# Kernel tuning notes

Hardware: AMD Instinct MI355X
Metric: run time of the kernel (lower is better)

The kernel has to match this reference:

```python
"""Hybrid autoregressive decoder trunk of DEPTH post-norm (DeepNorm) layers.

Even layers: stick-breaking attention heads and multi-head latent attention (MLA) heads run as
parallel head groups (one combined input projection, outputs concatenated, one output projection).
Odd layers: short gated convolution mixer y = W_out(B * conv3(C * (W_in x))).
Every layer: macaron pair of half-step SwiGLU FFNs, one before and one after the token mixer.
Each sub-layer: x <- LayerNorm(alpha * x + sublayer(x)), alpha = (2*DEPTH)^(1/4).

Input  x: (BATCH, SEQ, D_MODEL) float32
Output  : (BATCH, SEQ, D_MODEL)
"""
import jax, jax.numpy as jnp
from jax import lax

D_MODEL = 1024
BATCH = 4
SEQ = 8192
DEPTH = 4

Q_BLOCK = 128
SB_HEADS = 8
SB_HEAD_DIM = 64
MLA_HEADS = 8
MLA_NOPE_DIM = 64
MLA_ROPE_DIM = 32
MLA_V_DIM = 64
MLA_Q_RANK = 768
MLA_KV_RANK = 256
ROPE_THETA = 10000.0
CONV_WIDTH = D_MODEL
CONV_K = 3
D_FF = 2816
LN_EPS = 1e-5
RMS_EPS = 1e-6
DEEPNORM_ALPHA = (2 * DEPTH) ** 0.25
DEEPNORM_BETA = (8 * DEPTH) ** -0.25
N_EVEN = (DEPTH + 1) // 2
N_ODD = DEPTH // 2
SB_WIDTH = SB_HEADS * SB_HEAD_DIM
MLA_WIDTH = MLA_HEADS * MLA_V_DIM
MIX_IN_SPLITS = (SB_WIDTH, 2 * SB_WIDTH, 3 * SB_WIDTH,
                 3 * SB_WIDTH + MLA_Q_RANK, 3 * SB_WIDTH + MLA_Q_RANK + MLA_KV_RANK)
MIX_IN_WIDTH = 3 * SB_WIDTH + MLA_Q_RANK + MLA_KV_RANK + MLA_ROPE_DIM


def layer_norm(x, g, b):
    xf = x.astype(jnp.float32)
    mu = jnp.mean(xf, -1, keepdims=True)
    var = jnp.mean(jnp.square(xf - mu), -1, keepdims=True)
    y = (xf - mu) * lax.rsqrt(var + LN_EPS) * g.astype(jnp.float32) + b.astype(jnp.float32)
    return y.astype(x.dtype)


def rms_norm(x, g):
    xf = x.astype(jnp.float32)
    y = xf * lax.rsqrt(jnp.mean(xf * xf, -1, keepdims=True) + RMS_EPS) * g.astype(jnp.float32)
    return y.astype(x.dtype)


def swiglu(x, w_gate, w_up, w_down):
    return (jax.nn.silu(x @ w_gate) * (x @ w_up)) @ w_down


def rope_tables(seq, dtype):
    inv_freq = ROPE_THETA ** (-jnp.arange(0, MLA_ROPE_DIM, 2, dtype=jnp.float32) / MLA_ROPE_DIM)
    ang = jnp.arange(seq, dtype=jnp.float32)[:, None] * inv_freq[None, :]
    return jnp.cos(ang).astype(dtype), jnp.sin(ang).astype(dtype)


def apply_rope(x, cos, sin):
    half = x.shape[-1] // 2
    x1, x2 = x[..., :half], x[..., half:]
    return jnp.concatenate([x1 * cos - x2 * sin, x2 * cos + x1 * sin], axis=-1)


def to_blocks(t):
    b, s = t.shape[:2]
    return t.reshape(b, s // Q_BLOCK, Q_BLOCK, *t.shape[2:]).swapaxes(0, 1)


def from_blocks(t):
    nb, b, qb = t.shape[:3]
    return t.swapaxes(0, 1).reshape(b, nb * qb, *t.shape[3:])


def stick_breaking_attention(q, k, v):
    """q, k, v: (B, S, H, d). Strictly causal stick-breaking attention, no positional encoding.
    A[t,s] = beta[t,s] * prod_{s<j<t} (1 - beta[t,j]), beta = sigmoid(q_t.k_s / sqrt(d))."""
    seq, d = q.shape[1], q.shape[-1]
    scale = d ** -0.5
    key_pos = jnp.arange(seq)

    def one_block(args):
        qb, blk = args
        q_pos = blk * Q_BLOCK + jnp.arange(Q_BLOCK)
        z = jnp.einsum('bqhd,bkhd->bhqk', qb, k, preferred_element_type=jnp.float32) * scale
        past = key_pos[None, :] < q_pos[:, None]
        log_beta = jax.nn.log_sigmoid(z)
        log_not = jnp.where(past, log_beta - z, 0.0)
        later = lax.cumsum(log_not, axis=3, reverse=True) - log_not
        w = jnp.where(past, jnp.exp(log_beta + later), 0.0)
        return jnp.einsum('bhqk,bkhd->bqhd', w.astype(v.dtype), v)

    out = lax.map(one_block, (to_blocks(q), jnp.arange(seq // Q_BLOCK)))
    return from_blocks(out)


def mla_attention(q_nope, q_rope, k_nope, k_rope, v):
    """q_nope, k_nope: (B,S,H,dn); q_rope: (B,S,H,dr); k_rope: (B,S,dr) shared by all heads;
    v: (B,S,H,dv). Causal softmax attention (self included)."""
    seq = q_nope.shape[1]
    scale = (MLA_NOPE_DIM + MLA_ROPE_DIM) ** -0.5
    key_pos = jnp.arange(seq)

    def one_block(args):
        qn, qr, blk = args
        q_pos = blk * Q_BLOCK + jnp.arange(Q_BLOCK)
        s = (jnp.einsum('bqhd,bkhd->bhqk', qn, k_nope, preferred_element_type=jnp.float32)
             + jnp.einsum('bqhr,bkr->bhqk', qr, k_rope, preferred_element_type=jnp.float32)) * scale
        s = jnp.where(key_pos[None, :] <= q_pos[:, None], s, -jnp.inf)
        p = jax.nn.softmax(s, axis=-1)
        return jnp.einsum('bhqk,bkhd->bqhd', p.astype(v.dtype), v)

    out = lax.map(one_block, (to_blocks(q_nope), to_blocks(q_rope), jnp.arange(seq // Q_BLOCK)))
    return from_blocks(out)


def attention_group_mixer(x, w_in, q_norm_g, w_uq, kv_norm_g, w_ukv, w_out, cos, sin):
    """Parallel head groups: stick-breaking (8 heads) | MLA (8 heads). x: (B,S,D)."""
    b, s, _ = x.shape
    q_sb, k_sb, v_sb, c_q, c_kv, k_rope = jnp.split(x @ w_in, MIX_IN_SPLITS, axis=-1)
    sb_shape = (b, s, SB_HEADS, SB_HEAD_DIM)
    out_sb = stick_breaking_attention(q_sb.reshape(sb_shape), k_sb.reshape(sb_shape),
                                      v_sb.reshape(sb_shape)).reshape(b, s, SB_WIDTH)
    q = (rms_norm(c_q, q_norm_g) @ w_uq).reshape(b, s, MLA_HEADS, MLA_NOPE_DIM + MLA_ROPE_DIM)
    q_nope = q[..., :MLA_NOPE_DIM]
    q_rope = apply_rope(q[..., MLA_NOPE_DIM:], cos[:, None, :], sin[:, None, :])
    kv = (rms_norm(c_kv, kv_norm_g) @ w_ukv).reshape(b, s, MLA_HEADS, MLA_NOPE_DIM + MLA_V_DIM)
    k_nope, v = kv[..., :MLA_NOPE_DIM], kv[..., MLA_NOPE_DIM:]
    k_rope = apply_rope(k_rope, cos, sin)
    out_mla = mla_attention(q_nope, q_rope, k_nope, k_rope, v).reshape(b, s, MLA_WIDTH)
    return jnp.concatenate([out_sb, out_mla], axis=-1) @ w_out


def short_conv_mixer(x, w_in, conv_w, w_out):
    """y = W_out(B * conv3(C * h)), [B, C, h] = x W_in; causal depthwise width-3 conv."""
    gate_b, gate_c, h = jnp.split(x @ w_in, 3, axis=-1)
    u = gate_c * h
    conv = lax.conv_general_dilated(
        u, conv_w[:, None, :], window_strides=(1,), padding=[(CONV_K - 1, 0)],
        dimension_numbers=('NWC', 'WIO', 'NWC'), feature_group_count=CONV_WIDTH)
    return (gate_b * conv) @ w_out


def _dense(key, shape, fan_in, scale=1.0):
    return jax.random.normal(key, shape, jnp.float32) * (scale * fan_in ** -0.5)


def setup_inputs(seed: int = 0) -> dict:
    key = jax.random.key(seed)
    ks = jax.random.split(key, 16)
    n = lambda k, shape: jax.random.normal(k, shape, jnp.float32)
    mix_out_in = SB_WIDTH + MLA_WIDTH
    return {
        "x": n(ks[0], (BATCH, SEQ, D_MODEL)),
        "ln_g": 1.0 + 0.02 * n(ks[1], (DEPTH, 3, D_MODEL)),
        "ln_b": 0.02 * n(ks[2], (DEPTH, 3, D_MODEL)),
        "ffn_w_gate": _dense(ks[3], (DEPTH, 2, D_MODEL, D_FF), D_MODEL),
        "ffn_w_up": _dense(ks[4], (DEPTH, 2, D_MODEL, D_FF), D_MODEL),
        "ffn_w_down": _dense(ks[5], (DEPTH, 2, D_FF, D_MODEL), D_FF, DEEPNORM_BETA),
        "mix_w_in": _dense(ks[6], (N_EVEN, D_MODEL, MIX_IN_WIDTH), D_MODEL),
        "mla_q_norm_g": 1.0 + 0.02 * n(ks[7], (N_EVEN, MLA_Q_RANK)),
        "mla_w_uq": _dense(ks[8], (N_EVEN, MLA_Q_RANK, MLA_HEADS * (MLA_NOPE_DIM + MLA_ROPE_DIM)), MLA_Q_RANK),
        "mla_kv_norm_g": 1.0 + 0.02 * n(ks[9], (N_EVEN, MLA_KV_RANK)),
        "mla_w_ukv": _dense(ks[10], (N_EVEN, MLA_KV_RANK, MLA_HEADS * (MLA_NOPE_DIM + MLA_V_DIM)), MLA_KV_RANK),
        "mix_w_out": _dense(ks[11], (N_EVEN, mix_out_in, D_MODEL), mix_out_in, DEEPNORM_BETA),
        "conv_w_in": _dense(ks[12], (N_ODD, D_MODEL, 3 * CONV_WIDTH), D_MODEL),
        "conv_w": _dense(ks[13], (N_ODD, CONV_K, CONV_WIDTH), CONV_K),
        "conv_w_out": _dense(ks[14], (N_ODD, CONV_WIDTH, D_MODEL), CONV_WIDTH, DEEPNORM_BETA),
    }


def reference(x, ln_g, ln_b, ffn_w_gate, ffn_w_up, ffn_w_down, mix_w_in, mla_q_norm_g, mla_w_uq,
              mla_kv_norm_g, mla_w_ukv, mix_w_out, conv_w_in, conv_w, conv_w_out):
    cos, sin = rope_tables(x.shape[1], x.dtype)
    for layer in range(DEPTH):
        j = layer // 2
        f1 = swiglu(x, ffn_w_gate[layer, 0], ffn_w_up[layer, 0], ffn_w_down[layer, 0])
        x = layer_norm(DEEPNORM_ALPHA * x + 0.5 * f1, ln_g[layer, 0], ln_b[layer, 0])
        if layer % 2 == 0:
            m = attention_group_mixer(x, mix_w_in[j], mla_q_norm_g[j], mla_w_uq[j], mla_kv_norm_g[j],
                                      mla_w_ukv[j], mix_w_out[j], cos, sin)
        else:
            m = short_conv_mixer(x, conv_w_in[j], conv_w[j], conv_w_out[j])
        x = layer_norm(DEEPNORM_ALPHA * x + m, ln_g[layer, 1], ln_b[layer, 1])
        f2 = swiglu(x, ffn_w_gate[layer, 1], ffn_w_up[layer, 1], ffn_w_down[layer, 1])
        x = layer_norm(DEEPNORM_ALPHA * x + 0.5 * f2, ln_g[layer, 2], ln_b[layer, 2])
    return x
```

## Files before the change

### kernel.hip

```cpp
#include <hip/hip_runtime.h>
#include <hip/hip_cooperative_groups.h>
#include <cstdio>
#include <cstdint>
#include <cmath>
namespace cg = cooperative_groups;
__device__ __forceinline__ int fresh_lane() { int x; asm volatile("v_mbcnt_lo_u32_b32 %0, -1, 0\n\tv_mbcnt_hi_u32_b32 %0, -1, %0" : "=v"(x)); return x; }
namespace pg8 {
#define PG8_LAS __attribute__((address_space(3)))
typedef unsigned short bf16_t;
typedef short bf16x8 __attribute__((ext_vector_type(8)));
typedef float f32x4 __attribute__((ext_vector_type(4)));
typedef unsigned u32x4 __attribute__((ext_vector_type(4)));
constexpr int BM = 256, BK = 64, HALF = 128, HTB = HALF * BK * 2  , STAGE_BYTES = 8 * HTB, NXCD = 8, WGM = 8;

__host__ __device__ __forceinline__ int lds_byte(int r, int c) { const int st = (r >> 4) * 2 + (c >> 5), rr = r & 15, cc = c & 31, ob = rr * 64 + cc * 2; return st * 1024 + (ob ^ (((ob >> 9) & 1) << 5)); }
__host__ __device__ __forceinline__ void stage_rc(int b, int& R, int& C) { const int st = b / 1024, sb = b % 1024, swz = sb ^ (((sb >> 9) & 1) << 5); R = (st >> 1) * 16 + swz / 64; C = (st & 1) * 32 + (swz % 64) / 2; }
__host__ __device__ __forceinline__ int perm32(int rho) { const int n = rho >> 4, i = rho & 15; return 8 * (i >> 2) + 4 * n + (i & 3); }

struct Unit { int pm, pn; };
struct Gemm { const bf16_t* A; const bf16_t* Bt; int M, N, K; };

struct StaticOrder {
    int nM, nN, nwg, G, c;
    __host__ __device__ void init(int M, int N, int G_, int c_) { nM = M / BM; nN = N / BM; nwg = nM * nN; G = G_; c = c_; }
    __host__ __device__ bool next(int i, Unit& u) const {
        const long L = (long)i * G + c; if (L >= nwg) return false;
        int wgid = (int)L; { const int q = nwg / NXCD, r = nwg % NXCD, xcd = wgid % NXCD, off = wgid / NXCD; wgid = (xcd < r ? xcd * (q + 1) : r * (q + 1) + (xcd - r) * q) + off; }
        const int nig = WGM * nN, gid = wgid / nig, fm = gid * WGM, gsz = (nM - fm) < WGM ? (nM - fm) : WGM;
        u.pm = fm + ((wgid % nig) % gsz); u.pn = (wgid % nig) / gsz; return true;
    }
    __device__ __forceinline__ void a_ready(const Unit&) const {}
    __device__ __forceinline__ void done(const Unit&) const {}
};

__device__ __forceinline__ unsigned cvt_pk_bf16(float lo, float hi) { unsigned r; asm volatile("v_cvt_pk_bf16_f32 %0, %1, %2" : "=v"(r) : "v"(lo), "v"(hi)); return r; }
typedef unsigned u32x2 __attribute__((ext_vector_type(2)));
typedef float f32x2 __attribute__((ext_vector_type(2)));
__device__ __forceinline__ u32x4 pack8(const f32x4 v0, const f32x4 v1) { u32x4 w; w.x = cvt_pk_bf16(v0[0], v0[1]); w.y = cvt_pk_bf16(v0[2], v0[3]); w.z = cvt_pk_bf16(v1[0], v1[1]); w.w = cvt_pk_bf16(v1[2], v1[3]); return w; }
__device__ __forceinline__ f32x4 shfl32(const f32x4 v) { f32x4 p; p[0] = __shfl_xor(v[0], 32); p[1] = __shfl_xor(v[1], 32); p[2] = __shfl_xor(v[2], 32); p[3] = __shfl_xor(v[3], 32); return p; }
__device__ __forceinline__ f32x4 rope4(const f32x4 v, const float* cosT, const float* sinT, int pos, int fq, int n) {
    const f32x4 p = shfl32(v); const int i0 = (8 * fq + 4 * n) & 15;
    const f32x4 c = *(const f32x4*)(cosT + pos * 16 + i0), s = *(const f32x4*)(sinT + pos * 16 + i0);
    return fq < 2 ? v * c - p * s : v * c + p * s;
}
struct EpiSwiGLU { static constexpr bool PERM = true, AFTER_DRAIN = false, HAS_INIT = false; bf16_t* O; int ldc;
    __device__ __forceinline__ void operator()(const f32x4 (&acc)[2][2][4][2], const Unit& u, int wr, int wc, int fr, int fq) const {
        const int row0 = u.pm * BM + wr * 64 + fr, col0 = u.pn * HALF + wc * 32 + 8 * fq;
#pragma unroll
        for (int ai = 0; ai < 2; ++ai)
#pragma unroll
            for (int m = 0; m < 4; ++m) { bf16_t* rowp = O + (size_t)(row0 + ai * HALF + m * 16) * ldc + col0; f32x4 h[2];
#pragma unroll
                for (int n = 0; n < 2; ++n) { const f32x4 g = acc[ai][0][m][n], up = acc[ai][1][m][n];
#pragma unroll
                    for (int e = 0; e < 4; ++e) h[n][e] = g[e] * __builtin_amdgcn_rcpf(1.0f + __builtin_amdgcn_exp2f(-1.4426950408889634f * g[e])) * up[e]; }
                *(u32x4*)rowp = pack8(h[0], h[1]); }
    }
};
struct EpiResid { static constexpr bool PERM = false, AFTER_DRAIN = false, HAS_INIT = true; const float* base; float* out; const float* st; const float *g, *b; float s;
    __device__ __forceinline__ void init(f32x4 (&acc)[2][2][4][2], const Unit& u, int wr, int wc, int fr, int fq) const {
        const int row0 = u.pm * BM + wr * 64 + fr, col0 = u.pn * BM + wc * 32 + 4 * fq; const float as = 1.681792830507429f / s;
        const unsigned o0 = ((unsigned)row0 * 1024u + (unsigned)col0) * 4u;
        f32x4 gv[2][2], bv[2][2]; float mu8[8], rs8[8];
        if (st) {
#pragma unroll
            for (int it = 0; it < 8; ++it) { const int r = row0 + (it >> 2) * HALF + (it & 3) * 16; const f32x2 ms = *(const f32x2*)((const char*)st + (unsigned)r * 8u); mu8[it] = ms[0]; rs8[it] = ms[1]; }
#pragma unroll
            for (int bj = 0; bj < 2; ++bj)
#pragma unroll
                for (int n = 0; n < 2; ++n) { gv[bj][n] = *(const f32x4*)(g + col0 + bj * HALF + n * 16) * as; bv[bj][n] = *(const f32x4*)(b + col0 + bj * HALF + n * 16) * as; }
        }
#pragma unroll
        for (int ai = 0; ai < 2; ++ai) {
#pragma unroll
            for (int m = 0; m < 4; ++m)
#pragma unroll
                for (int bj = 0; bj < 2; ++bj)
#pragma unroll
                    for (int n = 0; n < 2; ++n) acc[ai][bj][m][n] = *(const f32x4*)((const char*)base + (o0 + (unsigned)((ai * HALF + m * 16) * 4096 + (bj * HALF + n * 16) * 4)));
#pragma unroll
            for (int m = 0; m < 4; ++m)
#pragma unroll
                for (int bj = 0; bj < 2; ++bj)
#pragma unroll
                    for (int n = 0; n < 2; ++n) { if (st) acc[ai][bj][m][n] = (acc[ai][bj][m][n] - mu8[ai * 4 + m]) * rs8[ai * 4 + m] * gv[bj][n] + bv[bj][n]; else acc[ai][bj][m][n] *= as; }
            asm volatile("" ::: "memory");
        }
    }
    __device__ __forceinline__ void operator()(const f32x4 (&acc)[2][2][4][2], const Unit& u, int wr, int wc, int fr, int fq) const {
        const int row0 = u.pm * BM + wr * 64 + fr, col0 = u.pn * BM + wc * 32 + 4 * fq;
#pragma unroll
        for (int ai = 0; ai < 2; ++ai)
#pragma unroll
            for (int m = 0; m < 4; ++m) { const size_t off = (size_t)(row0 + ai * HALF + m * 16) * 1024 + col0;
#pragma unroll
                for (int bj = 0; bj < 2; ++bj)
#pragma unroll
                    for (int n = 0; n < 2; ++n) *(f32x4*)(out + off + bj * HALF + n * 16) = acc[ai][bj][m][n] * s; }
    }
};
struct EpiMixIn { static constexpr bool PERM = true, AFTER_DRAIN = false, HAS_INIT = false;
    bf16_t *sb, *cq, *ckv, *kr; float *ssq_q, *ssq_kv; const float *cosT, *sinT; float qscale;
    __device__ __forceinline__ void operator()(const f32x4 (&acc)[2][2][4][2], const Unit& u, int wr, int wc, int fr, int fq) const {
        const int pn = u.pn, row0 = u.pm * BM + wr * 64 + fr;
        if (pn <= 9) {
            bf16_t* base; int ldc, colt; float sc = 1.f; float* ssq = nullptr;
            if (pn < 6) { base = sb; ldc = 1536; colt = pn * 256; if (pn < 2) sc = qscale; }
            else if (pn < 9) { base = cq; ldc = 768; colt = (pn - 6) * 256; ssq = ssq_q; }
            else { base = ckv; ldc = 256; colt = 0; ssq = ssq_kv; }
            const int col0 = colt + wc * 32 + 8 * fq;
#pragma unroll
            for (int ai = 0; ai < 2; ++ai)
#pragma unroll
                for (int m = 0; m < 4; ++m) { const int r = row0 + ai * HALF + m * 16; bf16_t* rowp = base + (size_t)r * ldc + col0; float ss = 0.f;
#pragma unroll
                    for (int bj = 0; bj < 2; ++bj) { const f32x4 v0 = acc[ai][bj][m][0] * sc, v1 = acc[ai][bj][m][1] * sc;
                        ss += (v0[0] * v0[0] + v0[1] * v0[1]) + (v0[2] * v0[2] + v0[3] * v0[3]) + (v1[0] * v1[0] + v1[1] * v1[1]) + (v1[2] * v1[2] + v1[3] * v1[3]);
                        *(u32x4*)(rowp + bj * HALF) = pack8(v0, v1); }
                    if (ssq) { ss += __shfl_xor(ss, 16); ss += __shfl_xor(ss, 32); if (fq == 0) atomicAdd(ssq + r, ss); } }
        } else if (wc == 0) {
#pragma unroll
            for (int ai = 0; ai < 2; ++ai)
#pragma unroll
                for (int m = 0; m < 4; ++m) { const int r = row0 + ai * HALF + m * 16, pos = r & 8191;
                    const f32x4 v0 = rope4(acc[ai][0][m][0], cosT, sinT, pos, fq, 0), v1 = rope4(acc[ai][0][m][1], cosT, sinT, pos, fq, 1);
                    *(u32x4*)(kr + (size_t)r * 32 + 8 * fq) = pack8(v0, v1); }
        }
    }
};
struct EpiQ { static constexpr bool PERM = true, AFTER_DRAIN = false, HAS_INIT = false; bf16_t* Q; const float* ssq; const float *cosT, *sinT; float c2;
    __device__ __forceinline__ void operator()(const f32x4 (&acc)[2][2][4][2], const Unit& u, int wr, int wc, int fr, int fq) const {
        const int row0 = u.pm * BM + wr * 64 + fr, col0 = u.pn * BM + wc * 32 + 8 * fq;
#pragma unroll
        for (int ai = 0; ai < 2; ++ai)
#pragma unroll
            for (int m = 0; m < 4; ++m) { const int r = row0 + ai * HALF + m * 16, pos = r & 8191; const float rs = c2 / sqrtf(ssq[r] * (1.0f / 768.0f) + 1e-6f);
#pragma unroll
                for (int bj = 0; bj < 2; ++bj) { const int G = 8 * u.pn + 4 * bj + wc; f32x4 v0 = acc[ai][bj][m][0] * rs, v1 = acc[ai][bj][m][1] * rs;
                    if (G % 3 == 2) { v0 = rope4(v0, cosT, sinT, pos, fq, 0); v1 = rope4(v1, cosT, sinT, pos, fq, 1); }
                    *(u32x4*)(Q + (size_t)r * 768 + col0 + bj * HALF) = pack8(v0, v1); } }
    }
};
struct EpiKV { static constexpr bool PERM = true, AFTER_DRAIN = false, HAS_INIT = false; bf16_t* KV; const float* ssq;
    __device__ __forceinline__ void operator()(const f32x4 (&acc)[2][2][4][2], const Unit& u, int wr, int wc, int fr, int fq) const {
        const int row0 = u.pm * BM + wr * 64 + fr, col0 = u.pn * BM + wc * 32 + 8 * fq;
#pragma unroll
        for (int ai = 0; ai < 2; ++ai)
#pragma unroll
            for (int m = 0; m < 4; ++m) { const int r = row0 + ai * HALF + m * 16; const float rs = 1.0f / sqrtf(ssq[r] * (1.0f / 256.0f) + 1e-6f);
#pragma unroll
                for (int bj = 0; bj < 2; ++bj) *(u32x4*)(KV + (size_t)r * 1024 + col0 + bj * HALF) = pack8(acc[ai][bj][m][0] * rs, acc[ai][bj][m][1] * rs); }
    }
};
struct EpiConvIn { static constexpr bool PERM = true, AFTER_DRAIN = false, HAS_INIT = false; bf16_t *U, *GB;
    __device__ __forceinline__ void operator()(const f32x4 (&acc)[2][2][4][2], const Unit& u, int wr, int wc, int fr, int fq) const {
        const int row0 = u.pm * BM + wr * 64 + fr, pn = u.pn;
#pragma unroll
        for (int ai = 0; ai < 2; ++ai)
#pragma unroll
            for (int m = 0; m < 4; ++m) { const size_t r = (size_t)(row0 + ai * HALF + m * 16);
                if (pn < 8) *(u32x4*)(U + r * 1024 + pn * HALF + wc * 32 + 8 * fq) = pack8(acc[ai][0][m][0] * acc[ai][1][m][0], acc[ai][0][m][1] * acc[ai][1][m][1]);
                else {
#pragma unroll
                    for (int bj = 0; bj < 2; ++bj) *(u32x4*)(GB + r * 1024 + (pn - 8) * BM + bj * HALF + wc * 32 + 8 * fq) = pack8(acc[ai][bj][m][0], acc[ai][bj][m][1]); } }
    }
};
template <class Epi, class Sched, bool ALIGN_EPI = false, bool SP2 = false>
__device__ __forceinline__ void gemm_phase(PG8_LAS unsigned char* lds, const Gemm g, const Sched& S, const Epi& E, const int wave_s) {
    const int lane = fresh_lane(), wid = wave_s, tid = wid * 64 + lane, wr = wid >> 2, wc = wid & 3, fr = lane & 15, fq = lane >> 4;
    const int K = g.K, nt = K / BK;
    unsigned voffA[2], voffB[2];
#pragma unroll
    for (int i = 0; i < 2; ++i) { int R, C; stage_rc(tid * 16 + i * 8192, R, C); const int Rb = Epi::PERM ? ((R & ~31) + perm32(R & 31)) : R;
        voffA[i] = (unsigned)(R * K + C) * 2u; voffB[i] = (unsigned)(Rb * K + C) * 2u; }
    const size_t kstep = (size_t)(BK * 2);
    const size_t hstep = (size_t)HALF * K * 2;
    const size_t tstep = 2 * hstep;
    const unsigned ldsw = (unsigned)wid * 1024u;
    const int aoff = lds_byte(wr * 64 + fr, fq * 8), boff = lds_byte(wc * 32 + fr, fq * 8);
#define PG8_SA(b, h) (((b) * 2 + (h)) * HTB)
#define PG8_SB(b, h) ((4 + (b) * 2 + (h)) * HTB)
#define PG8_STAGE(bufoff, gbase, voff) do { _Pragma("unroll") for (int _i = 0; _i < 2; ++_i) \
        __builtin_amdgcn_global_load_lds((const unsigned*)((const char*)(gbase) + (voff)[_i]), (PG8_LAS unsigned*)(lds + (bufoff) + ldsw + _i * 8192), 16, 0, 0); } while (0)
#define PG8_LDA(dst, b, h) do { _Pragma("unroll") for (int m = 0; m < 4; ++m) _Pragma("unroll") for (int k = 0; k < 2; ++k) dst[m][k] = *(const PG8_LAS bf16x8*)(lds + PG8_SA(b, h) + aoff + m * 2048 + k * 1024); } while (0)
#define PG8_LDB(dst, b, h) do { _Pragma("unroll") for (int n = 0; n < 2; ++n) _Pragma("unroll") for (int k = 0; k < 2; ++k) dst[n][k] = *(const PG8_LAS bf16x8*)(lds + PG8_SB(b, h) + boff + n * 2048 + k * 1024); } while (0)
#define PG8_MMA(ai, bj, At, Bt) do { __builtin_amdgcn_s_setprio(1); _Pragma("unroll") for (int m = 0; m < 4; ++m) _Pragma("unroll") for (int n = 0; n < 2; ++n) _Pragma("unroll") for (int k = 0; k < 2; ++k) \
        acc[ai][bj][m][n] = __builtin_amdgcn_mfma_f32_16x16x32_bf16(Bt[n][k], At[m][k], acc[ai][bj][m][n], 0, 0, 0); __builtin_amdgcn_s_setprio(0); } while (0)
#define PG8_WAIT_V(n) asm volatile("s_waitcnt vmcnt(" #n ")" ::: "memory")
#define PG8_WAIT_L(n) asm volatile("s_waitcnt lgkmcnt(" #n ")" ::: "memory")
#define PG8_BAR __builtin_amdgcn_s_barrier()
#define PG8_SCHED __builtin_amdgcn_sched_barrier(0)
    Unit cur, nxt; int ui = 0;
    if (!S.next(0, cur)) return;
    f32x4 acc[2][2][4][2];
    if constexpr (Epi::HAS_INIT) E.init(acc, cur, wr, wc, fr, fq); else {
#pragma unroll
    for (int a = 0; a < 2; ++a)
#pragma unroll
        for (int b = 0; b < 2; ++b)
#pragma unroll
            for (int m = 0; m < 4; ++m)
#pragma unroll
                for (int n = 0; n < 2; ++n) acc[a][b][m][n] = (f32x4){0.f, 0.f, 0.f, 0.f}; }
    bf16x8 At[4][2], B0[2][2], B1[2][2];
    const char* cA = (const char*)g.A + (size_t)cur.pm * tstep; const char* cB = (const char*)g.Bt + (size_t)cur.pn * tstep;
    S.a_ready(cur);
    if constexpr (SP2) {
        PG8_STAGE(PG8_SB(0, 0), cB, voffB); PG8_STAGE(PG8_SB(0, 1), cB + hstep, voffB); PG8_STAGE(PG8_SA(0, 0), cA, voffA); PG8_STAGE(PG8_SA(0, 1), cA + hstep, voffA);
        if (wr == 1) PG8_BAR;
        PG8_WAIT_V(2); PG8_BAR;
        PG8_STAGE(PG8_SB(1, 0), cB + kstep, voffB); PG8_STAGE(PG8_SA(1, 0), cA + kstep, voffA); PG8_STAGE(PG8_SB(1, 1), cB + hstep + kstep, voffB);
        PG8_WAIT_V(6); PG8_BAR;
    } else {
        PG8_STAGE(PG8_SB(0, 0), cB, voffB); PG8_STAGE(PG8_SA(0, 0), cA, voffA); PG8_STAGE(PG8_SB(0, 1), cB + hstep, voffB); PG8_STAGE(PG8_SA(0, 1), cA + hstep, voffA);
        if (wr == 1) PG8_BAR;
        PG8_WAIT_V(4); PG8_BAR;
        PG8_STAGE(PG8_SB(1, 0), cB + kstep, voffB); PG8_STAGE(PG8_SA(1, 0), cA + kstep, voffA); PG8_STAGE(PG8_SB(1, 1), cB + hstep + kstep, voffB);
        PG8_WAIT_V(6); PG8_BAR;
    }
    for (;;) {
        const bool has_next = S.next(ui + 1, nxt);
        const char* nA = has_next ? (const char*)g.A + (size_t)nxt.pm * tstep : cA; const char* nB = has_next ? (const char*)g.Bt + (size_t)nxt.pn * tstep : cB;
        for (int t = 0; t < nt; t += 2) {
            const bool last = (t == nt - 2);
            const char* a1 = cA + (size_t)(t + 1) * kstep;
            const char* a2 = last ? nA : cA + (size_t)(t + 2) * kstep; const char* b2 = last ? nB : cB + (size_t)(t + 2) * kstep;
            const char* a3 = a2 + kstep; const char* b3 = b2 + kstep;
            if (last && has_next) S.a_ready(nxt);
            if constexpr (SP2) {
            PG8_LDB(B0, 0, 0); PG8_LDB(B1, 0, 1); PG8_SCHED; PG8_LDA(At, 0, 0); PG8_STAGE(PG8_SA(1, 1), a1 + hstep, voffA);
            PG8_WAIT_V(8); PG8_WAIT_L(0); PG8_BAR; PG8_MMA(0, 0, At, B0); PG8_MMA(0, 1, At, B1); PG8_BAR; PG8_SCHED;
            PG8_LDA(At, 0, 1); PG8_STAGE(PG8_SB(0, 0), b2, voffB); PG8_STAGE(PG8_SB(0, 1), b2 + hstep, voffB); PG8_STAGE(PG8_SA(0, 0), a2, voffA);
            PG8_WAIT_V(8); PG8_WAIT_L(0); PG8_BAR; PG8_MMA(1, 0, At, B0); PG8_MMA(1, 1, At, B1); PG8_BAR; PG8_SCHED;
            PG8_LDB(B0, 1, 0); PG8_LDB(B1, 1, 1); PG8_SCHED; PG8_LDA(At, 1, 0); PG8_STAGE(PG8_SA(0, 1), a2 + hstep, voffA);
            PG8_WAIT_V(8); PG8_WAIT_L(0); PG8_BAR; PG8_MMA(0, 0, At, B0); PG8_MMA(0, 1, At, B1); PG8_BAR; PG8_SCHED;
            PG8_LDA(At, 1, 1); PG8_STAGE(PG8_SB(1, 0), b3, voffB); PG8_STAGE(PG8_SB(1, 1), b3 + hstep, voffB); PG8_STAGE(PG8_SA(1, 0), a3, voffA);
            PG8_WAIT_V(8); PG8_WAIT_L(0); PG8_BAR; PG8_MMA(1, 0, At, B0); PG8_MMA(1, 1, At, B1); PG8_BAR; PG8_SCHED;
            } else {
            PG8_LDB(B0, 0, 0); PG8_SCHED; PG8_LDA(At, 0, 0); PG8_STAGE(PG8_SA(1, 1), a1 + hstep, voffA);
            PG8_WAIT_L(8); PG8_BAR; PG8_WAIT_L(0); PG8_MMA(0, 0, At, B0); PG8_BAR; PG8_SCHED;
            PG8_LDB(B1, 0, 1); PG8_STAGE(PG8_SB(0, 0), b2, voffB);
            PG8_BAR; PG8_WAIT_L(0); PG8_MMA(0, 1, At, B1); PG8_BAR;
            PG8_LDA(At, 0, 1); PG8_STAGE(PG8_SA(0, 0), a2, voffA);
            PG8_BAR; PG8_WAIT_L(0); PG8_MMA(1, 0, At, B0); PG8_BAR; PG8_SCHED;
            PG8_STAGE(PG8_SB(0, 1), b2 + hstep, voffB);
            PG8_WAIT_V(6); PG8_BAR; PG8_MMA(1, 1, At, B1); PG8_BAR;
            PG8_LDB(B0, 1, 0); PG8_SCHED; PG8_LDA(At, 1, 0); PG8_STAGE(PG8_SA(0, 1), a2 + hstep, voffA);
            PG8_WAIT_L(8); PG8_BAR; PG8_WAIT_L(0); PG8_MMA(0, 0, At, B0); PG8_BAR; PG8_SCHED;
            PG8_LDB(B1, 1, 1); PG8_STAGE(PG8_SB(1, 0), b3, voffB);
            PG8_BAR; PG8_WAIT_L(0); PG8_MMA(0, 1, At, B1); PG8_BAR;
            PG8_LDA(At, 1, 1); PG8_STAGE(PG8_SA(1, 0), a3, voffA);
            PG8_BAR; PG8_WAIT_L(0); PG8_MMA(1, 0, At, B0); PG8_BAR; PG8_SCHED;
            PG8_STAGE(PG8_SB(1, 1), b3 + hstep, voffB);
            PG8_WAIT_V(6); PG8_BAR; PG8_MMA(1, 1, At, B1); PG8_BAR;
            }
        }
        if constexpr (ALIGN_EPI) { if (wr == 0) PG8_BAR; }
        if constexpr (!Epi::AFTER_DRAIN) { E(acc, cur, wr, wc, fr, fq); S.done(cur); }
        if (!has_next) break;
        if constexpr (Epi::HAS_INIT) E.init(acc, nxt, wr, wc, fr, fq); else {
#pragma unroll
        for (int a = 0; a < 2; ++a)
#pragma unroll
            for (int b = 0; b < 2; ++b)
#pragma unroll
                for (int m = 0; m < 4; ++m)
#pragma unroll
                    for (int n = 0; n < 2; ++n) acc[a][b][m][n] = (f32x4){0.f, 0.f, 0.f, 0.f}; }
        cur = nxt; cA = nA; cB = nB; ++ui;
        if constexpr (ALIGN_EPI) { if (wr == 1) PG8_BAR; }
    }
    PG8_WAIT_V(0);
    if constexpr (!ALIGN_EPI) { if (wr == 0) PG8_BAR; }
    PG8_BAR;
    if constexpr (Epi::AFTER_DRAIN) { E.fused(acc, cur, wr, wc, fr, fq, lds, wid, lane); S.done(cur); }
#undef PG8_SA
#undef PG8_SB
#undef PG8_STAGE
#undef PG8_LDA
#undef PG8_LDB
#undef PG8_MMA
#undef PG8_WAIT_V
#undef PG8_WAIT_L
#undef PG8_BAR
#undef PG8_SCHED
}
}
#ifndef PG8_SP2
#define PG8_SP2 true
#endif
#ifndef PG8_ALIGN
#define PG8_ALIGN true
#endif
#define LAS __attribute__((address_space(3)))
typedef unsigned short bf16_t;
typedef short bf16x8 __attribute__((ext_vector_type(8)));
typedef short s16x4 __attribute__((ext_vector_type(4)));
typedef float f32x4 __attribute__((ext_vector_type(4)));
typedef float f32x16 __attribute__((ext_vector_type(16)));
typedef unsigned u32x4 __attribute__((ext_vector_type(4)));
typedef unsigned u32x2 __attribute__((ext_vector_type(2)));
typedef float f32x2_t __attribute__((ext_vector_type(2))); typedef __bf16 bf16x2_t __attribute__((ext_vector_type(2)));
__device__ __forceinline__ unsigned cvtpk(float lo, float hi) { f32x2_t v = {lo, hi}; bf16x2_t b = __builtin_convertvector(v, bf16x2_t); return __builtin_bit_cast(unsigned, b); }
__device__ __forceinline__ s16x4 vtr(const LAS unsigned char* p) { return __builtin_bit_cast(s16x4, __builtin_amdgcn_ds_read_tr16_b64_v4i16((LAS s16x4*)p)); }
__device__ __forceinline__ int crow(int r, int hi) { return (r & 3) + 8 * (r >> 2) + 4 * hi; }
__device__ __forceinline__ bf16x8 packp(const f32x16& p, int b) { u32x4 w; w.x = cvtpk(p[b], p[b + 1]); w.y = cvtpk(p[b + 2], p[b + 3]); w.z = cvtpk(p[b + 4], p[b + 5]); w.w = cvtpk(p[b + 6], p[b + 7]); return __builtin_bit_cast(bf16x8, w); }
__device__ __forceinline__ bf16x8 vfrag(const LAS unsigned char* vp) { const s16x4 lo = vtr(vp), hi = vtr(vp + 512); return (bf16x8){lo[0], lo[1], lo[2], lo[3], hi[0], hi[1], hi[2], hi[3]}; }

constexpr int SEQ = 8192;
constexpr int KP = 208;
constexpr int MLA_KB = 64 * KP, MLA_STAGE = MLA_KB + 8192;

__device__ __forceinline__ void mla_unit(int b, int h, int qb, const bf16_t* Q, const bf16_t* KV, const bf16_t* KR, bf16_t* O, LAS unsigned char* lds, const int wave_s) {
    const int lane = fresh_lane(), wid = wave_s, tid = wid * 64 + lane, r = lane & 31, hi = lane >> 5;
    const size_t rowbase = (size_t)b * SEQ; const int q0 = qb * 256;
    bf16x8 qf[6];
    { const bf16_t* qp = Q + (rowbase + q0 + wid * 32 + r) * 768 + h * 96 + hi * 8;
#pragma unroll
      for (int ks = 0; ks < 6; ++ks) qf[ks] = *(const bf16x8*)(qp + ks * 16); }
    const int NT = 4 * qb + 4;
    const int lrow = tid >> 3, lch = tid & 7;
    const bf16_t* kvsrc = KV + (rowbase + lrow) * 1024 + h * 128 + lch * 8;
    const int kdst = lrow * KP + lch * 16;
    const int vdst = MLA_KB + (lch >> 2) * 4096 + (lrow >> 3) * 512 + (lrow & 7) * 64 + (lch & 3) * 16;
    const int rrow = (tid & 255) >> 2, rch = tid & 3;
    const bf16_t* krsrc = KR + (rowbase + rrow) * 32 + rch * 8;
    const int rdst = rrow * KP + 128 + rch * 16;
    u32x4 kreg, vreg, rreg = {0u, 0u, 0u, 0u};
#define MLA_LOADT(t) do { kreg = *(const u32x4*)(kvsrc + (size_t)(t) * 65536); vreg = *(const u32x4*)(kvsrc + (size_t)(t) * 65536 + 64); if (tid < 256) rreg = *(const u32x4*)(krsrc + (size_t)(t) * 2048); } while (0)
#define MLA_STORET(s) do { *(LAS u32x4*)(lds + (s) * MLA_STAGE + kdst) = kreg; *(LAS u32x4*)(lds + (s) * MLA_STAGE + vdst) = vreg; if (tid < 256) *(LAS u32x4*)(lds + (s) * MLA_STAGE + rdst) = rreg; } while (0)
    MLA_LOADT(0); MLA_STORET(0); __syncthreads();
    float mx = 0.f, l = 0.f; f32x16 o0 = {}, o1 = {}, negm = {};
    const int ka = r * KP + hi * 16;
    const int va = MLA_KB + ((lane >> 4) & 1) * 32 + (lane & 3) * 8 + (4 * hi + ((lane & 15) >> 2)) * 64;
    for (int t = 0; t < NT; ++t) {
        const int st = t & 1; const bool more = (t + 1 < NT);
        if (more) MLA_LOADT(t + 1);
        const int jb = t - (NT - 4);
        const bool active = (jb < 0) || (64 * jb <= wid * 32 + 31);
        if (active) {
            const LAS unsigned char* Ks = lds + st * MLA_STAGE;
            f32x16 p0, p1;
#pragma unroll
            for (int ks = 0; ks < 6; ++ks) {
                const bf16x8 a0 = *(const LAS bf16x8*)(Ks + ka + ks * 32), a1 = *(const LAS bf16x8*)(Ks + ka + 32 * KP + ks * 32);
                p0 = __builtin_amdgcn_mfma_f32_32x32x16_bf16(a0, qf[ks], ks == 0 ? negm : p0, 0, 0, 0);
                p1 = __builtin_amdgcn_mfma_f32_32x32x16_bf16(a1, qf[ks], ks == 0 ? negm : p1, 0, 0, 0);
            }
            if (jb >= 0) { const int qrel = wid * 32 + r, kb = 64 * jb + 4 * hi;
#pragma unroll
                for (int i = 0; i < 16; ++i) { const int kv = kb + (i & 3) + 8 * (i >> 2); if (kv > qrel) p0[i] = -INFINITY; if (kv + 32 > qrel) p1[i] = -INFINITY; } }
            float ra = fmaxf(fmaxf(p0[0], p0[1]), p1[0]), rb = fmaxf(fmaxf(p0[2], p0[3]), p1[1]); ra = fmaxf(fmaxf(ra, p1[2]), p1[3]);
#pragma unroll
            for (int i = 4; i < 16; i += 4) { ra = fmaxf(fmaxf(ra, p0[i]), p0[i + 1]); rb = fmaxf(fmaxf(rb, p0[i + 2]), p0[i + 3]); ra = fmaxf(fmaxf(ra, p1[i]), p1[i + 1]); rb = fmaxf(fmaxf(rb, p1[i + 2]), p1[i + 3]); }
            float rm = fmaxf(ra, rb); rm = fmaxf(rm, __shfl_xor(rm, 32));
            if (t == 0 || __any(rm > 8.0f)) {
                const float d = (t == 0) ? rm : fmaxf(rm, 0.f); mx += d;
#pragma unroll
                for (int i = 0; i < 16; ++i) { p0[i] -= d; p1[i] -= d; negm[i] = -mx; }
                const float alpha = __builtin_amdgcn_exp2f(-d); l *= alpha;
#pragma unroll
                for (int i = 0; i < 16; ++i) { o0[i] *= alpha; o1[i] *= alpha; }
            }
            float sa = 0.f, sb2 = 0.f;
#pragma unroll
            for (int i = 0; i < 16; ++i) { p0[i] = __builtin_amdgcn_exp2f(p0[i]); p1[i] = __builtin_amdgcn_exp2f(p1[i]); sa += p0[i]; sb2 += p1[i]; }
            l += sa + sb2;
            const bf16x8 pw0 = packp(p0, 0), pw1 = packp(p0, 8), pw2 = packp(p1, 0), pw3 = packp(p1, 8);
            const LAS unsigned char* vp = Ks + va;
            o0 = __builtin_amdgcn_mfma_f32_32x32x16_bf16(vfrag(vp), pw0, o0, 0, 0, 0);
            o1 = __builtin_amdgcn_mfma_f32_32x32x16_bf16(vfrag(vp + 4096), pw0, o1, 0, 0, 0);
            o0 = __builtin_amdgcn_mfma_f32_32x32x16_bf16(vfrag(vp + 1024), pw1, o0, 0, 0, 0);
            o1 = __builtin_amdgcn_mfma_f32_32x32x16_bf16(vfrag(vp + 4096 + 1024), pw1, o1, 0, 0, 0);
            o0 = __builtin_amdgcn_mfma_f32_32x32x16_bf16(vfrag(vp + 2048), pw2, o0, 0, 0, 0);
            o1 = __builtin_amdgcn_mfma_f32_32x32x16_bf16(vfrag(vp + 4096 + 2048), pw2, o1, 0, 0, 0);
            o0 = __builtin_amdgcn_mfma_f32_32x32x16_bf16(vfrag(vp + 3072), pw3, o0, 0, 0, 0);
            o1 = __builtin_amdgcn_mfma_f32_32x32x16_bf16(vfrag(vp + 4096 + 3072), pw3, o1, 0, 0, 0);
        }
        if (more) MLA_STORET(st ^ 1);
        __syncthreads();
    }
#undef MLA_LOADT
#undef MLA_STORET
    l += __shfl_xor(l, 32);
    const float inv = 1.0f / l;
    bf16_t* op = O + (rowbase + q0 + wid * 32 + r) * 1024 + 512 + h * 64 + 4 * hi;
#pragma unroll
    for (int g = 0; g < 4; ++g) {
        u32x2 w0, w1; w0.x = cvtpk(o0[4 * g] * inv, o0[4 * g + 1] * inv); w0.y = cvtpk(o0[4 * g + 2] * inv, o0[4 * g + 3] * inv);
        w1.x = cvtpk(o1[4 * g] * inv, o1[4 * g + 1] * inv); w1.y = cvtpk(o1[4 * g + 2] * inv, o1[4 * g + 3] * inv);
        *(u32x2*)(op + 8 * g) = w0; *(u32x2*)(op + 32 + 8 * g) = w1;
    }
}

__device__ __forceinline__ void sb_half(f32x16& p, float& carry, int kvb, int hi, int tq, bool diag) {
    float ln[16];
#pragma unroll
    for (int i = 0; i < 16; ++i) { const float y = p[i]; const float sp = fmaxf(y, 0.f) + __builtin_amdgcn_logf(1.0f + __builtin_amdgcn_exp2f(-fabsf(y)));
        float a = -sp, lb = y - sp;
        if (diag) { const bool valid = (kvb + crow(i, hi)) < tq; a = valid ? a : 0.f; lb = valid ? lb : -INFINITY; }
        ln[i] = a; p[i] = lb; }
    float T[4], PT[4];
#pragma unroll
    for (int g = 0; g < 4; ++g) { T[g] = (ln[4 * g] + ln[4 * g + 1]) + (ln[4 * g + 2] + ln[4 * g + 3]); PT[g] = __shfl_xor(T[g], 32); }
    float own[4], pin[5];
    own[3] = 0.f; own[2] = T[3]; own[1] = own[2] + T[2]; own[0] = own[1] + T[1];
    pin[4] = 0.f; pin[3] = PT[3]; pin[2] = pin[3] + PT[2]; pin[1] = pin[2] + PT[1]; pin[0] = pin[1] + PT[0];
#pragma unroll
    for (int g = 0; g < 4; ++g) { const float S = carry + own[g] + (hi == 0 ? pin[g] : pin[g + 1]);
        const float e3 = S, e2 = e3 + ln[4 * g + 3], e1 = e2 + ln[4 * g + 2], e0 = e1 + ln[4 * g + 1];
        p[4 * g + 3] = __builtin_amdgcn_exp2f(p[4 * g + 3] + e3); p[4 * g + 2] = __builtin_amdgcn_exp2f(p[4 * g + 2] + e2);
        p[4 * g + 1] = __builtin_amdgcn_exp2f(p[4 * g + 1] + e1); p[4 * g] = __builtin_amdgcn_exp2f(p[4 * g] + e0); }
    carry += own[0] + T[0] + pin[0];
}
__device__ __forceinline__ void sb_wave(int b, int h, int t0, const bf16_t* SBq, bf16_t* O, LAS unsigned char* Vs) {
    const int lane = fresh_lane();
    const int r = lane & 31, hi = lane >> 5;
    const size_t rowbase = (size_t)b * SEQ;
    bf16x8 qf[4];
    { const bf16_t* qp = SBq + (rowbase + t0 + r) * 1536 + h * 64 + hi * 8;
#pragma unroll
      for (int ks = 0; ks < 4; ++ks) qf[ks] = *(const bf16x8*)(qp + ks * 16); }
    const bf16_t* Kh = SBq + rowbase * 1536 + 512 + h * 64 + hi * 8;
    const bf16_t* Vh = SBq + rowbase * 1536 + 1024 + h * 64;
    const int va = ((lane >> 4) & 1) * 32 + (lane & 3) * 8 + (4 * hi + ((lane & 15) >> 2)) * 64;
    const int tq = t0 + r, jd = t0 >> 6;
    float R = 0.f; f32x16 o0 = {}, o1 = {};
    for (int j = jd; j >= 0; --j) {
#pragma unroll
        for (int i = 0; i < 8; ++i) { const int row = i * 8 + (lane >> 3), ch = lane & 7;
            const u32x4 v = *(const u32x4*)(Vh + (size_t)(64 * j + row) * 1536 + ch * 8);
            *(LAS u32x4*)(Vs + (ch >> 2) * 4096 + (row >> 3) * 512 + (row & 7) * 64 + (ch & 3) * 16) = v; }
        f32x16 p0 = {}, p1 = {};
#pragma unroll
        for (int ks = 0; ks < 4; ++ks) {
            const bf16x8 a0 = *(const bf16x8*)(Kh + (size_t)(64 * j + r) * 1536 + ks * 16), a1 = *(const bf16x8*)(Kh + (size_t)(64 * j + 32 + r) * 1536 + ks * 16);
            p0 = __builtin_amdgcn_mfma_f32_32x32x16_bf16(a0, qf[ks], p0, 0, 0, 0);
            p1 = __builtin_amdgcn_mfma_f32_32x32x16_bf16(a1, qf[ks], p1, 0, 0, 0);
        }
        const bool diag = (j == jd);
        sb_half(p1, R, 64 * j + 32, hi, tq, diag);
        sb_half(p0, R, 64 * j, hi, tq, diag);
        const bf16x8 pw0 = packp(p0, 0), pw1 = packp(p0, 8), pw2 = packp(p1, 0), pw3 = packp(p1, 8);
        const LAS unsigned char* vp = Vs + va;
        o0 = __builtin_amdgcn_mfma_f32_32x32x16_bf16(vfrag(vp), pw0, o0, 0, 0, 0);
        o1 = __builtin_amdgcn_mfma_f32_32x32x16_bf16(vfrag(vp + 4096), pw0, o1, 0, 0, 0);
        o0 = __builtin_amdgcn_mfma_f32_32x32x16_bf16(vfrag(vp + 1024), pw1, o0, 0, 0, 0);
        o1 = __builtin_amdgcn_mfma_f32_32x32x16_bf16(vfrag(vp + 4096 + 1024), pw1, o1, 0, 0, 0);
        o0 = __builtin_amdgcn_mfma_f32_32x32x16_bf16(vfrag(vp + 2048), pw2, o0, 0, 0, 0);
        o1 = __builtin_amdgcn_mfma_f32_32x32x16_bf16(vfrag(vp + 4096 + 2048), pw2, o1, 0, 0, 0);
        o0 = __builtin_amdgcn_mfma_f32_32x32x16_bf16(vfrag(vp + 3072), pw3, o0, 0, 0, 0);
        o1 = __builtin_amdgcn_mfma_f32_32x32x16_bf16(vfrag(vp + 4096 + 3072), pw3, o1, 0, 0, 0);
        if (__all(R < -32.0f)) break;
    }
    bf16_t* op = O + (rowbase + t0 + r) * 1024 + h * 64 + 4 * hi;
#pragma unroll
    for (int g = 0; g < 4; ++g) {
        u32x2 w0, w1; w0.x = cvtpk(o0[4 * g], o0[4 * g + 1]); w0.y = cvtpk(o0[4 * g + 2], o0[4 * g + 3]);
        w1.x = cvtpk(o1[4 * g], o1[4 * g + 1]); w1.y = cvtpk(o1[4 * g + 2], o1[4 * g + 3]);
        *(u32x2*)(op + 8 * g) = w0; *(u32x2*)(op + 32 + 8 * g) = w1;
    }
}
#define XB_TMO      128
#define XB_XCNT(j)  (256  + 64 * (j))
#define XB_XSUB(j)  (1280 + 64 * (j))
#define XB_XGEN(j)  (2304 + 64 * (j))
#define XB_TOP      3328
#define XB_TOPGEN   3392
#define XCD_BAR_WORDS 3456
#define XB_SPIN_CAP (1u << 18)

__device__ __forceinline__ unsigned xb_ld(unsigned* p)              { return __hip_atomic_load(p, __ATOMIC_RELAXED, __HIP_MEMORY_SCOPE_AGENT); }
__device__ __forceinline__ unsigned xb_add(unsigned* p, unsigned v) { return __hip_atomic_fetch_add(p, v, __ATOMIC_RELAXED, __HIP_MEMORY_SCOPE_AGENT); }
__device__ __forceinline__ unsigned xb_xcc_id() { return (unsigned)__builtin_amdgcn_s_getreg((3 << 11) | 20) & 0xFu; }
#define XB_SPIN(cond, bar) do { unsigned _sp = 0; while (cond) { __builtin_amdgcn_s_sleep(1); \
    if ((++_sp & 255u) == 0u) { if (xb_ld(&(bar)[XB_TMO])) break; if (_sp > XB_SPIN_CAP) { atomicAdd(&(bar)[XB_TMO], 1u); break; } } } } while (0)

struct XcdBarrier {
    unsigned* bar; unsigned x;
    volatile LAS unsigned* st;
};

__device__ __forceinline__ XcdBarrier xcd_barrier_post(unsigned* bar, volatile LAS unsigned* st) {
    XcdBarrier b; b.bar = bar; b.x = xb_xcc_id(); b.st = st;
    if (threadIdx.x == 0) (void)xb_add(&bar[XB_XCNT(b.x)], 1u);
    return b;
}
__device__ __forceinline__ void xcd_barrier_complete(unsigned* bar, unsigned x, unsigned& nloc, unsigned& nx) {
    const unsigned G = gridDim.x * gridDim.y * gridDim.z;
    unsigned sum, cnt, mine, sp = 0u;
    for (;;) {
        sum = 0u; cnt = 0u; mine = 0u;
#pragma unroll
        for (unsigned j = 0; j < 16; ++j) { const unsigned c = xb_ld(&bar[XB_XCNT(j)]); sum += c; cnt += (c > 0u) ? 1u : 0u; mine = (j == x) ? c : mine; }
        if (sum == G) break;
        __builtin_amdgcn_s_sleep(1);
        if ((++sp & 255u) == 0u) { if (xb_ld(&bar[XB_TMO])) break; if (sp > XB_SPIN_CAP) { atomicAdd(&bar[XB_TMO], 1u); break; } }
    }
    nloc = mine > 0u ? mine : 1u; nx = cnt > 0u ? cnt : 1u;
}

__device__ __forceinline__ void xcd_barrier(const XcdBarrier& b) {
    asm volatile("s_waitcnt vmcnt(0)" ::: "memory");
    __syncthreads();
    if (threadIdx.x == 0) {
        unsigned* bar = b.bar;
        __builtin_amdgcn_s_waitcnt(0);
        unsigned nloc = b.st[0], nx = b.st[1];
        if (nloc == 0u) { xcd_barrier_complete(bar, b.x, nloc, nx); b.st[0] = nloc; b.st[1] = nx; }
        const unsigned old = xb_add(&bar[XB_XSUB(b.x)], 1u);
        const unsigned gen = old / nloc;
        if (old + 1u == (gen + 1u) * nloc) {
            __builtin_amdgcn_fence(__ATOMIC_RELEASE, "agent");
            asm volatile("s_waitcnt vmcnt(0)" ::: "memory");
            const unsigned og = xb_add(&bar[XB_TOP], 1u);
            const unsigned tg = og / nx;
            if (og + 1u == (tg + 1u) * nx) xb_add(&bar[XB_TOPGEN], 1u);
            else XB_SPIN(xb_ld(&bar[XB_TOPGEN]) == tg, bar);
            __builtin_amdgcn_fence(__ATOMIC_ACQUIRE, "agent");
            xb_add(&bar[XB_XGEN(b.x)], 1u);
            asm volatile("s_waitcnt vmcnt(0)" ::: "memory");
        } else {
            XB_SPIN(xb_ld(&bar[XB_XGEN(b.x)]) == gen, bar);
            __builtin_amdgcn_fence(__ATOMIC_ACQUIRE, "agent");
            asm volatile("s_waitcnt vmcnt(0)" ::: "memory");
        }
    }
    __syncthreads();
}

constexpr int NWAVES = 8, NTHR = 512;
constexpr int M = 4 * SEQ, D = 1024, DFF = 2816, DEPTH = 4;
constexpr int LDS_BYTES = 147456;
constexpr size_t MiB = 1u << 20;
constexpr size_t WS_BAR = 512 * 1024, WS_BAR_BYTES = 16384; constexpr int MISC_OFF = 131072 + 320;
constexpr size_t WS_STAT = 640 * 1024;
constexpr size_t WS_SSQ = 0, WS_COS = 1 * MiB, WS_SIN = 1 * MiB + 512 * 1024, WS_W = 2 * MiB, WS_XB = 170 * MiB, WS_H = 234 * MiB, WS_Q = 410 * MiB, WS_END = 458 * MiB;
constexpr size_t W_FFN = 8650752, W_FFN_D = 5767168, W_EVEN = 69206016, W_EVEN_SZ = 4784128, W_UQ = 2883584, W_UKV = 3473408, W_MOUT = 3735552, W_ODD = W_EVEN + 2 * W_EVEN_SZ, W_ODD_SZ = 4194304, W_COUT = 3145728;
constexpr float ALPHA = 1.681792830507429f;
constexpr float LOG2E = 1.4426950408889634f;

__device__ __forceinline__ unsigned f2bf(float f) { unsigned u = __builtin_bit_cast(unsigned, f); return (u + 0x7fffu + ((u >> 16) & 1u)) >> 16; }
__device__ __forceinline__ unsigned pk2(float lo, float hi) { return f2bf(lo) | (f2bf(hi) << 16); }
__device__ __forceinline__ float wave_sum(float v) {
#pragma unroll
    for (int o = 1; o < 64; o <<= 1) v += __shfl_xor(v, o);
    return v;
}
__device__ __forceinline__ void transpose_item(const float* W, int K, int N, bf16_t* WT, int k0, int n0, int drow0, const float* gk, LAS float* scr, int lane) {
    const int c4 = (lane & 7) * 4, kr = lane >> 3;
    f32x4 v[8]; float gg[8];
#pragma unroll
    for (int i = 0; i < 8; ++i) { const int kk = i * 8 + kr; v[i] = *(const f32x4*)(W + (size_t)(k0 + kk) * N + n0 + c4); gg[i] = gk ? gk[k0 + kk] : 1.f; }
#pragma unroll
    for (int i = 0; i < 8; ++i) { const int kk = i * 8 + kr; v[i] *= gg[i];
#pragma unroll
        for (int e = 0; e < 4; ++e) scr[kk * 33 + c4 + e] = v[i][e]; }
    asm volatile("s_waitcnt lgkmcnt(0)" ::: "memory");
    const int c = lane & 7;
#pragma unroll
    for (int j = 0; j < 4; ++j) { const int n = (lane >> 3) + 8 * j; const LAS float* sp = scr + (8 * c) * 33 + n;
        u32x4 o; o.x = pk2(sp[0 * 33], sp[1 * 33]); o.y = pk2(sp[2 * 33], sp[3 * 33]); o.z = pk2(sp[4 * 33], sp[5 * 33]); o.w = pk2(sp[6 * 33], sp[7 * 33]);
        *(u32x4*)(WT + (size_t)(drow0 + n) * K + k0 + 8 * c) = o; }
    asm volatile("s_waitcnt lgkmcnt(0)" ::: "memory");
}

struct Args { const float* in[15]; float* out; unsigned char* ws; float inv_freq[16]; int pad[2]; };

__global__ void __launch_bounds__(NTHR, 2) mega_fwd(Args a) {
    extern __shared__ __attribute__((aligned(16))) unsigned char lds_raw[];
    LAS unsigned char* lds = (LAS unsigned char*)lds_raw;
    cg::grid_group grid = cg::this_grid();
    const int wave0 = __builtin_amdgcn_readfirstlane(threadIdx.x >> 6), wave = wave0;
    const int G0 = gridDim.x, bx0 = blockIdx.x, vcu0 = (G0 % 8 == 0) ? (bx0 % 8) * (G0 / 8) + bx0 / 8 : bx0; const int G = G0, bx = bx0, vcu = vcu0;
    const int gw = vcu * NWAVES + wave, NGW = G * NWAVES;
    if (threadIdx.x < 64) ((LAS unsigned*)(lds + 131072))[threadIdx.x * 2] = 0u, ((LAS unsigned*)(lds + 131072))[threadIdx.x * 2 + 1] = 0u;
    __syncthreads();
    XcdBarrier xbar = xcd_barrier_post((unsigned*)(a.ws + WS_BAR), (volatile LAS unsigned*)(lds + MISC_OFF) + 8);
    const float* x_in = a.in[0]; const float* ln_g = a.in[1]; const float* ln_b = a.in[2];
    const float* w_gate = a.in[3]; const float* w_up = a.in[4]; const float* w_down = a.in[5];
    const float* mix_w_in = a.in[6]; const float* q_norm_g = a.in[7]; const float* w_uq = a.in[8]; const float* kv_norm_g = a.in[9]; const float* w_ukv = a.in[10]; const float* mix_w_out = a.in[11];
    const float* conv_w_in = a.in[12]; const float* conv_w = a.in[13]; const float* conv_w_out = a.in[14];
    float* const out0 = a.out; unsigned char* const ws0 = a.ws; float* out = out0; unsigned char* ws = ws0;
    float* ssq_q = (float*)(ws + WS_SSQ); float* ssq_kv = ssq_q + M;
    float* cosT = (float*)(ws + WS_COS); float* sinT = (float*)(ws + WS_SIN);
    bf16_t* Wc = (bf16_t*)(ws + WS_W); bf16_t* XB = (bf16_t*)(ws + WS_XB); bf16_t* H = (bf16_t*)(ws + WS_H); bf16_t* Qb = (bf16_t*)(ws + WS_Q);
    bf16_t* SBb = H; bf16_t* CQ = H + (size_t)M * 1536; bf16_t* CKV = CQ + (size_t)M * 768; bf16_t* KR = CKV + (size_t)M * 256; bf16_t* AO = CQ; bf16_t* KVb = XB;
    bf16_t* Ub = H; bf16_t* GBb = H + (size_t)M * 1024; bf16_t* CA = XB;

    {
        const int lane = fresh_lane(), tid = wave * 64 + lane;
        LAS float* scr = (LAS float*)(lds + wave * 16384);
        constexpr int I_FFN = 1408, I_FFNLF = 3 * I_FFN, I_ALLFFN = 8 * I_FFNLF, I_MIN = 1296, I_UQ = 288, I_UKV = 128, I_MOUT = 512, I_EVEN = I_MIN + I_UQ + I_UKV + I_MOUT, I_CIN = 1536, I_COUT = 512, I_ODD = I_CIN + I_COUT;
        constexpr int NITEMS = I_ALLFFN + 2 * I_EVEN + 2 * I_ODD;
        for (int it = gw; it < NITEMS; it += NGW) {
            if (it < I_ALLFFN) {
                const int lf = it / I_FFNLF, r2 = it % I_FFNLF, which = r2 / I_FFN, item = r2 % I_FFN;
                bf16_t* wb = Wc + (size_t)lf * W_FFN;
                if (which < 2) { const int kb = item / 88, nb = item % 88;
                    transpose_item((which == 0 ? w_gate : w_up) + (size_t)lf * D * DFF, D, DFF, wb, 64 * kb, 32 * nb, 256 * (nb >> 2) + 32 * (nb & 3) + (which ? 128 : 0), nullptr, scr, lane); }
                else { const int kb = item / 32, nb = item % 32;
                    transpose_item(w_down + (size_t)lf * DFF * D, DFF, D, wb + W_FFN_D, 64 * kb, 32 * nb, 32 * nb, nullptr, scr, lane); }
            } else if (it < I_ALLFFN + 2 * I_EVEN) {
                const int r1 = it - I_ALLFFN, j = r1 / I_EVEN; int r2 = r1 % I_EVEN;
                bf16_t* wb = Wc + W_EVEN + (size_t)j * W_EVEN_SZ;
                if (r2 < I_MIN) { const int kb = r2 / 81, nb = r2 % 81; transpose_item(mix_w_in + (size_t)j * D * 2592, D, 2592, wb, 64 * kb, 32 * nb, 32 * nb, nullptr, scr, lane); continue; } r2 -= I_MIN;
                if (r2 < I_UQ) { const int kb = r2 / 24, nb = r2 % 24; transpose_item(w_uq + (size_t)j * 768 * 768, 768, 768, wb + W_UQ, 64 * kb, 32 * nb, 32 * nb, q_norm_g + j * 768, scr, lane); continue; } r2 -= I_UQ;
                if (r2 < I_UKV) { const int kb = r2 / 32, nb = r2 % 32; transpose_item(w_ukv + (size_t)j * 256 * 1024, 256, 1024, wb + W_UKV, 64 * kb, 32 * nb, 32 * nb, kv_norm_g + j * 256, scr, lane); continue; } r2 -= I_UKV;
                { const int kb = r2 / 32, nb = r2 % 32; transpose_item(mix_w_out + (size_t)j * D * D, D, D, wb + W_MOUT, 64 * kb, 32 * nb, 32 * nb, nullptr, scr, lane); }
            } else {
                const int r1 = it - I_ALLFFN - 2 * I_EVEN, j = r1 / I_ODD; int r2 = r1 % I_ODD;
                bf16_t* wb = Wc + W_ODD + (size_t)j * W_ODD_SZ;
                if (r2 < I_CIN) { const int kb = r2 / 96, nb = r2 % 96; int drow;
                    if (nb < 32) drow = 256 * (8 + (nb >> 3)) + 32 * (nb & 7);
                    else { const int c = (nb - 32) & 31; drow = 256 * (c >> 2) + 32 * (c & 3) + (nb >= 64 ? 128 : 0); }
                    transpose_item(conv_w_in + (size_t)j * D * 3072, D, 3072, wb, 64 * kb, 32 * nb, drow, nullptr, scr, lane); }
                else { r2 -= I_CIN; const int kb = r2 / 32, nb = r2 % 32; transpose_item(conv_w_out + (size_t)j * D * D, D, D, wb + W_COUT, 64 * kb, 32 * nb, 32 * nb, nullptr, scr, lane); }
            }
        }
        const int gt = vcu * NTHR + tid, NGT = G * NTHR;
        for (int i = gt; i < SEQ * 16; i += NGT) { const int pos = i >> 4, fi = i & 15; const float ang = (float)pos * a.inv_freq[fi];
            const double rev = (double)ang * 0.15915494309189535; const float fr = (float)(rev - floor(rev));
            cosT[i] = __builtin_amdgcn_cosf(fr); sinT[i] = __builtin_amdgcn_sinf(fr); }
        for (size_t i = gt; i < (size_t)M * D / 8; i += NGT) { const f32x4 v0 = ((const f32x4*)x_in)[2 * i], v1 = ((const f32x4*)x_in)[2 * i + 1];
            u32x4 o; o.x = pk2(v0[0], v0[1]); o.y = pk2(v0[2], v0[3]); o.z = pk2(v1[0], v1[1]); o.w = pk2(v1[2], v1[3]); ((u32x4*)XB)[i] = o; }
    }
    grid.sync();

    for (int l = 0; l < DEPTH; ++l) {
        const int j = l >> 1;
        for (int sub = 0; sub < 3; ++sub) {
            int G = G0, bx = bx0, vcu = vcu0, wave = wave0; unsigned char* ws = ws0; float* out = out0;
            asm volatile("" : "+s"(G), "+s"(bx), "+s"(vcu), "+s"(wave), "+s"(ws), "+s"(out));
            const int gw = vcu * NWAVES + wave, NGW = G * NWAVES;
            float* ssq_q = (float*)(ws + WS_SSQ); float* ssq_kv = ssq_q + M; float* cosT = (float*)(ws + WS_COS); float* sinT = (float*)(ws + WS_SIN);
            bf16_t* Wc = (bf16_t*)(ws + WS_W); bf16_t* XB = (bf16_t*)(ws + WS_XB); bf16_t* H = (bf16_t*)(ws + WS_H); bf16_t* Qb = (bf16_t*)(ws + WS_Q);
            bf16_t* SBb = H; bf16_t* CQ = H + (size_t)M * 1536; bf16_t* CKV = CQ + (size_t)M * 768; bf16_t* KR = CKV + (size_t)M * 256; bf16_t* AO = CQ; bf16_t* KVb = XB;
            bf16_t* Ub = H; bf16_t* GBb = H + (size_t)M * 1024; bf16_t* CA = XB;
            if (sub != 1) {
                const int lf = l * 2 + (sub >> 1);
                const bf16_t* wb = Wc + (size_t)lf * W_FFN;
                { pg8::Gemm g{XB, wb, M, 2 * DFF, D}; pg8::StaticOrder S; S.init(M, 2 * DFF, G, bx); pg8::EpiSwiGLU E{H, DFF};
                  pg8::gemm_phase<pg8::EpiSwiGLU, pg8::StaticOrder, PG8_ALIGN, PG8_SP2>(lds, g, S, E, wave); }
                xcd_barrier(xbar);
                { pg8::Gemm g{H, wb + W_FFN_D, M, D, DFF}; pg8::StaticOrder S; S.init(M, D, G, bx); pg8::EpiResid E{(l == 0 && sub == 0) ? x_in : out, out, (l == 0 && sub == 0) ? nullptr : (const float*)(ws + WS_STAT), ln_g + (size_t)(l * 3 + sub - 1) * D, ln_b + (size_t)(l * 3 + sub - 1) * D, 0.5f};
                  pg8::gemm_phase<pg8::EpiResid, pg8::StaticOrder, PG8_ALIGN, PG8_SP2>(lds, g, S, E, wave); }
                xcd_barrier(xbar);
            } else if ((l & 1) == 0) {
                const bf16_t* wb = Wc + W_EVEN + (size_t)j * W_EVEN_SZ;
                { pg8::Gemm g{XB, wb, M, 2816, D}; pg8::StaticOrder S; S.init(M, 2816, G, bx); pg8::EpiMixIn E{SBb, CQ, CKV, KR, ssq_q, ssq_kv, cosT, sinT, 0.125f * LOG2E};
                  pg8::gemm_phase<pg8::EpiMixIn, pg8::StaticOrder, PG8_ALIGN, PG8_SP2>(lds, g, S, E, wave); }
                xcd_barrier(xbar);
                { pg8::Gemm g{CQ, wb + W_UQ, M, 768, 768}; pg8::StaticOrder S; S.init(M, 768, G, bx); pg8::EpiQ E{Qb, ssq_q, cosT, sinT, 0.10206207261596575f * LOG2E};
                  pg8::gemm_phase<pg8::EpiQ, pg8::StaticOrder, PG8_ALIGN, PG8_SP2>(lds, g, S, E, wave); }
                { pg8::Gemm g{CKV, wb + W_UKV, M, 1024, 256}; pg8::StaticOrder S; S.init(M, 1024, G, G - 1 - bx); pg8::EpiKV E{KVb, ssq_kv};
                  pg8::gemm_phase<pg8::EpiKV, pg8::StaticOrder, PG8_ALIGN, PG8_SP2>(lds, g, S, E, wave); }
                xcd_barrier(xbar);
                for (int i = 0; i * G + vcu < 1024; ++i) { const int L = i * G + vcu, bh = (L & 255) >> 3, s = L & 7, rd = L >> 8, qb = rd == 0 ? s : rd == 1 ? 15 - s : rd == 2 ? 16 + s : 31 - s;
                    sb_wave(bh >> 3, bh & 7, qb * 256 + wave * 32, SBb, AO, lds + wave * 8192); }
                __syncthreads();
                for (int i = 0; i * G + vcu < 1024; ++i) { const int L = i * G + vcu, bh = (L & 255) >> 3, s = L & 7, rd = L >> 8, qb = rd == 0 ? s : rd == 1 ? 15 - s : rd == 2 ? 16 + s : 31 - s;
                    mla_unit(bh >> 3, bh & 7, qb, Qb, KVb, KR, AO, lds, wave); }
                xcd_barrier(xbar);
                { pg8::Gemm g{AO, wb + W_MOUT, M, D, D}; pg8::StaticOrder S; S.init(M, D, G, bx); pg8::EpiResid E{out, out, (const float*)(ws + WS_STAT), ln_g + (size_t)(l * 3 + sub - 1) * D, ln_b + (size_t)(l * 3 + sub - 1) * D, 1.0f};
                  pg8::gemm_phase<pg8::EpiResid, pg8::StaticOrder, PG8_ALIGN, PG8_SP2>(lds, g, S, E, wave); }
                xcd_barrier(xbar);
            } else {
                const bf16_t* wb = Wc + W_ODD + (size_t)j * W_ODD_SZ;
                { pg8::Gemm g{XB, wb, M, 3072, D}; pg8::StaticOrder S; S.init(M, 3072, G, bx); pg8::EpiConvIn E{Ub, GBb};
                  pg8::gemm_phase<pg8::EpiConvIn, pg8::StaticOrder, PG8_ALIGN, PG8_SP2>(lds, g, S, E, wave); }
                xcd_barrier(xbar);
                { const float* cw = conv_w + (size_t)j * 3 * D; const int gt = vcu * NTHR + wave * 64 + fresh_lane(), NGT = G * NTHR;
                  for (int idx = gt; idx < M * 128; idx += NGT) { const int row = idx >> 7, c8 = (idx & 127) * 8, t = row & (SEQ - 1);
                    const u32x4 z4 = {0u, 0u, 0u, 0u};
                    const u32x4 u0 = *(const u32x4*)(Ub + (size_t)row * 1024 + c8), u1 = t >= 1 ? *(const u32x4*)(Ub + (size_t)(row - 1) * 1024 + c8) : z4, u2 = t >= 2 ? *(const u32x4*)(Ub + (size_t)(row - 2) * 1024 + c8) : z4;
                    const u32x4 gb = *(const u32x4*)(GBb + (size_t)row * 1024 + c8);
                    float o[8];
#pragma unroll
                    for (int e = 0; e < 8; ++e) { const int sh = (e & 1) * 16; const unsigned msk = 0xffffu;
                        const float fu0 = __builtin_bit_cast(float, ((u0[e >> 1] >> sh) & msk) << 16), fu1 = __builtin_bit_cast(float, ((u1[e >> 1] >> sh) & msk) << 16), fu2 = __builtin_bit_cast(float, ((u2[e >> 1] >> sh) & msk) << 16), fg = __builtin_bit_cast(float, ((gb[e >> 1] >> sh) & msk) << 16);
                        o[e] = fg * (cw[c8 + e] * fu2 + cw[D + c8 + e] * fu1 + cw[2 * D + c8 + e] * fu0); }
                    u32x4 w; w.x = pk2(o[0], o[1]); w.y = pk2(o[2], o[3]); w.z = pk2(o[4], o[5]); w.w = pk2(o[6], o[7]);
                    *(u32x4*)(CA + (size_t)row * 1024 + c8) = w; } }
                xcd_barrier(xbar);
                { pg8::Gemm g{CA, wb + W_COUT, M, D, D}; pg8::StaticOrder S; S.init(M, D, G, bx); pg8::EpiResid E{out, out, (const float*)(ws + WS_STAT), ln_g + (size_t)(l * 3 + sub - 1) * D, ln_b + (size_t)(l * 3 + sub - 1) * D, 1.0f};
                  pg8::gemm_phase<pg8::EpiResid, pg8::StaticOrder, PG8_ALIGN, PG8_SP2>(lds, g, S, E, wave); }
                xcd_barrier(xbar);
            }
            { const int lane = fresh_lane(); const float* gp = ln_g + (size_t)(l * 3 + sub) * D; const float* bp = ln_b + (size_t)(l * 3 + sub) * D;
              const bool last = (l == DEPTH - 1 && sub == 2); float* stt = (float*)(ws + WS_STAT);
              f32x4 gv[4], bv[4];
#pragma unroll
              for (int q = 0; q < 4; ++q) { gv[q] = ((const f32x4*)gp)[lane + 64 * q]; bv[q] = ((const f32x4*)bp)[lane + 64 * q]; }
              for (int m = gw; m < M; m += NGW) { f32x4* xr = (f32x4*)(out + (size_t)m * D) + lane; f32x4 v[4]; float s = 0.f;
#pragma unroll
                for (int q = 0; q < 4; ++q) { v[q] = xr[64 * q]; s += (v[q][0] + v[q][1]) + (v[q][2] + v[q][3]); }
                const float mean = wave_sum(s) * (1.0f / D); float s2 = 0.f;
#pragma unroll
                for (int q = 0; q < 4; ++q) { v[q] = v[q] - mean; s2 += (v[q][0] * v[q][0] + v[q][1] * v[q][1]) + (v[q][2] * v[q][2] + v[q][3] * v[q][3]); }
                const float rstd = 1.0f / sqrtf(wave_sum(s2) * (1.0f / D) + 1e-5f);
                u32x2* o8 = (u32x2*)(XB + (size_t)m * D) + lane;
#pragma unroll
                for (int q = 0; q < 4; ++q) { const f32x4 y = v[q] * rstd * gv[q] + bv[q]; if (last) xr[64 * q] = y; u32x2 w; w.x = pk2(y[0], y[1]); w.y = pk2(y[2], y[3]); o8[64 * q] = w; }
                if (lane == 0) { ssq_q[m] = 0.f; ssq_kv[m] = 0.f; stt[2 * m] = mean; stt[2 * m + 1] = rstd; } } }
            if (!(l == DEPTH - 1 && sub == 2)) xcd_barrier(xbar);
        }
    }
}

extern "C" void kernel_launch(void* const* d_in, const int* in_sizes, int n_in, void* d_out, int out_size, void* d_ws, size_t ws_size, hipStream_t stream) {
    static int grid = 0;
    if (grid == 0) {
        if (n_in != 15 || out_size != M * D || ws_size < WS_END) { fprintf(stderr, "kernel_launch: unexpected problem (n_in %d out %d ws %zu)\n", n_in, out_size, ws_size); grid = -1; return; }
        int dev = 0, cus = 0, per_cu = 0;
        hipGetDevice(&dev); hipDeviceGetAttribute(&cus, hipDeviceAttributeMultiprocessorCount, dev);
        if (hipFuncSetAttribute((const void*)mega_fwd, hipFuncAttributeMaxDynamicSharedMemorySize, LDS_BYTES) != hipSuccess) { fprintf(stderr, "kernel_launch: hipFuncSetAttribute failed\n"); grid = -1; return; }
        if (hipOccupancyMaxActiveBlocksPerMultiprocessor(&per_cu, (const void*)mega_fwd, NTHR, LDS_BYTES) != hipSuccess || per_cu < 1) { fprintf(stderr, "kernel_launch: occupancy query says %d\n", per_cu); per_cu = 1; }
        (void)hipGetLastError();
        grid = cus * 1;
    }
    if (grid < 0) return;
    Args a{};
    for (int i = 0; i < 15; ++i) a.in[i] = (const float*)d_in[i];
    a.out = (float*)d_out; a.ws = (unsigned char*)d_ws;
    for (int i = 0; i < 16; ++i) a.inv_freq[i] = powf(10000.0f, -(float)i / 16.0f);
    (void)hipMemsetAsync((char*)d_ws + WS_BAR, 0, WS_BAR_BYTES, stream);
    void* args[] = {&a};
    hipError_t e = hipLaunchCooperativeKernel((const void*)mega_fwd, dim3(grid), dim3(NTHR), args, LDS_BYTES, stream);
    if (e != hipSuccess) fprintf(stderr, "cooperative launch failed: %s (grid %d)\n", hipGetErrorString(e), grid);
}
```

Baseline: 7.521 ms.

## Double MLA KV tile per stage and trim epilogue register pressure

The MLA attention loop now stages two 64-row KV/rope tiles per pipeline step, which halves the number of barriers and global-load rounds for each query block. Epilogue structs now take only the workspace base and compute buffer pointers and scalar constants from compile-time offsets, cutting per-phase argument registers. The per-phase macros pin loop-invariant values in scalar registers, and the LayerNorm row pass prefetches the next row before reducing the current one. The larger stage uses more LDS per buffer, and the added prefetch raises VGPR pressure.

New measurement: 7.434 ms. Within noise of the previous version (-1.2%).

```diff
diff --git a/kernel.hip b/kernel.hip
--- a/kernel.hip
+++ b/kernel.hip
@@ -4,6 +4,13 @@
 #include <cstdint>
 #include <cmath>
 namespace cg = cooperative_groups;
+
+constexpr int SEQ = 8192, M = 4 * SEQ, D = 1024, DFF = 2816, DEPTH = 4;
+constexpr size_t MiB = 1u << 20;
+constexpr size_t WS_BAR = 512 * 1024, WS_BAR_BYTES = 16384; constexpr int MISC_OFF = 131072 + 320;
+constexpr size_t WS_STAT = 640 * 1024;
+constexpr size_t WS_SSQ = 0, WS_COS = 1 * MiB, WS_SIN = 1 * MiB + 512 * 1024, WS_W = 2 * MiB, WS_XB = 170 * MiB, WS_H = 234 * MiB, WS_Q = 410 * MiB, WS_END = 458 * MiB;
+constexpr size_t WS_SB = WS_H, WS_CQ = WS_H + (size_t)M * 1536 * 2, WS_CKV = WS_CQ + (size_t)M * 768 * 2, WS_KR = WS_CKV + (size_t)M * 256 * 2, WS_AO = WS_CQ, WS_KV = WS_XB, WS_U = WS_H, WS_GB = WS_H + (size_t)M * 1024 * 2, WS_CA = WS_XB;
 __device__ __forceinline__ int fresh_lane() { int x; asm volatile("v_mbcnt_lo_u32_b32 %0, -1, 0\n\tv_mbcnt_hi_u32_b32 %0, -1, %0" : "=v"(x)); return x; }
 namespace pg8 {
 #define PG8_LAS __attribute__((address_space(3)))
@@ -43,8 +50,9 @@
     const f32x4 c = *(const f32x4*)(cosT + pos * 16 + i0), s = *(const f32x4*)(sinT + pos * 16 + i0);
     return fq < 2 ? v * c - p * s : v * c + p * s;
 }
-struct EpiSwiGLU { static constexpr bool PERM = true, AFTER_DRAIN = false, HAS_INIT = false; bf16_t* O; int ldc;
+struct EpiSwiGLU { static constexpr bool PERM = true, AFTER_DRAIN = false, HAS_INIT = false; unsigned char* ws;
     __device__ __forceinline__ void operator()(const f32x4 (&acc)[2][2][4][2], const Unit& u, int wr, int wc, int fr, int fq) const {
+        bf16_t* O = (bf16_t*)(ws + WS_H); constexpr int ldc = DFF;
         const int row0 = u.pm * BM + wr * 64 + fr, col0 = u.pn * HALF + wc * 32 + 8 * fq;
 #pragma unroll
         for (int ai = 0; ai < 2; ++ai)
@@ -57,8 +65,9 @@
                 *(u32x4*)rowp = pack8(h[0], h[1]); }
     }
 };
-struct EpiResid { static constexpr bool PERM = false, AFTER_DRAIN = false, HAS_INIT = true; const float* base; float* out; const float* st; const float *g, *b; float s;
+struct EpiResid { static constexpr bool PERM = false, AFTER_DRAIN = false, HAS_INIT = true; const float* base; float* out; unsigned char* ws; const float *ln_g, *ln_b; int k; float s;
     __device__ __forceinline__ void init(f32x4 (&acc)[2][2][4][2], const Unit& u, int wr, int wc, int fr, int fq) const {
+        const float* st = k > 0 ? (const float*)(ws + WS_STAT) : nullptr; const float* g = ln_g + (size_t)(k > 0 ? k - 1 : 0) * D; const float* b = ln_b + (size_t)(k > 0 ? k - 1 : 0) * D;
         const int row0 = u.pm * BM + wr * 64 + fr, col0 = u.pn * BM + wc * 32 + 4 * fq; const float as = 1.681792830507429f / s;
         const unsigned o0 = ((unsigned)row0 * 1024u + (unsigned)col0) * 4u;
         f32x4 gv[2][2], bv[2][2]; float mu8[8], rs8[8];
@@ -100,8 +109,10 @@
     }
 };
 struct EpiMixIn { static constexpr bool PERM = true, AFTER_DRAIN = false, HAS_INIT = false;
-    bf16_t *sb, *cq, *ckv, *kr; float *ssq_q, *ssq_kv; const float *cosT, *sinT; float qscale;
+    unsigned char* ws;
     __device__ __forceinline__ void operator()(const f32x4 (&acc)[2][2][4][2], const Unit& u, int wr, int wc, int fr, int fq) const {
+        bf16_t *sb = (bf16_t*)(ws + WS_SB), *cq = (bf16_t*)(ws + WS_CQ), *ckv = (bf16_t*)(ws + WS_CKV), *kr = (bf16_t*)(ws + WS_KR); float *ssq_q = (float*)(ws + WS_SSQ), *ssq_kv = ssq_q + M;
+        const float *cosT = (const float*)(ws + WS_COS), *sinT = (const float*)(ws + WS_SIN); constexpr float qscale = 0.125f * 1.4426950408889634f;
         const int pn = u.pn, row0 = u.pm * BM + wr * 64 + fr;
         if (pn <= 9) {
             bf16_t* base; int ldc, colt; float sc = 1.f; float* ssq = nullptr;
@@ -128,8 +139,9 @@
         }
     }
 };
-struct EpiQ { static constexpr bool PERM = true, AFTER_DRAIN = false, HAS_INIT = false; bf16_t* Q; const float* ssq; const float *cosT, *sinT; float c2;
+struct EpiQ { static constexpr bool PERM = true, AFTER_DRAIN = false, HAS_INIT = false; unsigned char* ws;
     __device__ __forceinline__ void operator()(const f32x4 (&acc)[2][2][4][2], const Unit& u, int wr, int wc, int fr, int fq) const {
+        bf16_t* Q = (bf16_t*)(ws + WS_Q); const float* ssq = (const float*)(ws + WS_SSQ); const float *cosT = (const float*)(ws + WS_COS), *sinT = (const float*)(ws + WS_SIN); constexpr float c2 = 0.10206207261596575f * 1.4426950408889634f;
         const int row0 = u.pm * BM + wr * 64 + fr, col0 = u.pn * BM + wc * 32 + 8 * fq;
 #pragma unroll
         for (int ai = 0; ai < 2; ++ai)
@@ -141,8 +153,9 @@
                     *(u32x4*)(Q + (size_t)r * 768 + col0 + bj * HALF) = pack8(v0, v1); } }
     }
 };
-struct EpiKV { static constexpr bool PERM = true, AFTER_DRAIN = false, HAS_INIT = false; bf16_t* KV; const float* ssq;
+struct EpiKV { static constexpr bool PERM = true, AFTER_DRAIN = false, HAS_INIT = false; unsigned char* ws;
     __device__ __forceinline__ void operator()(const f32x4 (&acc)[2][2][4][2], const Unit& u, int wr, int wc, int fr, int fq) const {
+        bf16_t* KV = (bf16_t*)(ws + WS_KV); const float* ssq = (const float*)(ws + WS_SSQ) + M;
         const int row0 = u.pm * BM + wr * 64 + fr, col0 = u.pn * BM + wc * 32 + 8 * fq;
 #pragma unroll
         for (int ai = 0; ai < 2; ++ai)
@@ -152,8 +165,9 @@
                 for (int bj = 0; bj < 2; ++bj) *(u32x4*)(KV + (size_t)r * 1024 + col0 + bj * HALF) = pack8(acc[ai][bj][m][0] * rs, acc[ai][bj][m][1] * rs); }
     }
 };
-struct EpiConvIn { static constexpr bool PERM = true, AFTER_DRAIN = false, HAS_INIT = false; bf16_t *U, *GB;
+struct EpiConvIn { static constexpr bool PERM = true, AFTER_DRAIN = false, HAS_INIT = false; unsigned char* ws;
     __device__ __forceinline__ void operator()(const f32x4 (&acc)[2][2][4][2], const Unit& u, int wr, int wc, int fr, int fq) const {
+        bf16_t *U = (bf16_t*)(ws + WS_U), *GB = (bf16_t*)(ws + WS_GB);
         const int row0 = u.pm * BM + wr * 64 + fr, pn = u.pn;
 #pragma unroll
         for (int ai = 0; ai < 2; ++ai)
@@ -303,14 +317,18 @@
 typedef float f32x2_t __attribute__((ext_vector_type(2))); typedef __bf16 bf16x2_t __attribute__((ext_vector_type(2)));
 __device__ __forceinline__ unsigned cvtpk(float lo, float hi) { f32x2_t v = {lo, hi}; bf16x2_t b = __builtin_convertvector(v, bf16x2_t); return __builtin_bit_cast(unsigned, b); }
 __device__ __forceinline__ s16x4 vtr(const LAS unsigned char* p) { return __builtin_bit_cast(s16x4, __builtin_amdgcn_ds_read_tr16_b64_v4i16((LAS s16x4*)p)); }
+__device__ __forceinline__ f32x16 zero16() { float z = 0.f; asm volatile("" : "+v"(z)); f32x16 r;
+#pragma unroll
+    for (int i = 0; i < 16; ++i) r[i] = z;
+    return r; }
 __device__ __forceinline__ int crow(int r, int hi) { return (r & 3) + 8 * (r >> 2) + 4 * hi; }
 __device__ __forceinline__ bf16x8 packp(const f32x16& p, int b) { u32x4 w; w.x = cvtpk(p[b], p[b + 1]); w.y = cvtpk(p[b + 2], p[b + 3]); w.z = cvtpk(p[b + 4], p[b + 5]); w.w = cvtpk(p[b + 6], p[b + 7]); return __builtin_bit_cast(bf16x8, w); }
 __device__ __forceinline__ bf16x8 vfrag(const LAS unsigned char* vp) { const s16x4 lo = vtr(vp), hi = vtr(vp + 512); return (bf16x8){lo[0], lo[1], lo[2], lo[3], hi[0], hi[1], hi[2], hi[3]}; }
 
-constexpr int SEQ = 8192;
 constexpr int KP = 208;
 constexpr int MLA_KB = 64 * KP, MLA_STAGE = MLA_KB + 8192;
 
+constexpr int MLA_KB2 = 128 * KP, MLA_STAGE2 = MLA_KB2 + 16384;
 __device__ __forceinline__ void mla_unit(int b, int h, int qb, const bf16_t* Q, const bf16_t* KV, const bf16_t* KR, bf16_t* O, LAS unsigned char* lds, const int wave_s) {
     const int lane = fresh_lane(), wid = wave_s, tid = wid * 64 + lane, r = lane & 31, hi = lane >> 5;
     const size_t rowbase = (size_t)b * SEQ; const int q0 = qb * 256;
@@ -318,28 +336,31 @@
     { const bf16_t* qp = Q + (rowbase + q0 + wid * 32 + r) * 768 + h * 96 + hi * 8;
 #pragma unroll
       for (int ks = 0; ks < 6; ++ks) qf[ks] = *(const bf16x8*)(qp + ks * 16); }
-    const int NT = 4 * qb + 4;
+    const int NT = 4 * qb + 4, NT2 = NT >> 1;
     const int lrow = tid >> 3, lch = tid & 7;
     const bf16_t* kvsrc = KV + (rowbase + lrow) * 1024 + h * 128 + lch * 8;
     const int kdst = lrow * KP + lch * 16;
-    const int vdst = MLA_KB + (lch >> 2) * 4096 + (lrow >> 3) * 512 + (lrow & 7) * 64 + (lch & 3) * 16;
-    const int rrow = (tid & 255) >> 2, rch = tid & 3;
+    const int vdst = MLA_KB2 + (lch >> 2) * 4096 + (lrow >> 3) * 512 + (lrow & 7) * 64 + (lch & 3) * 16;
+    const int rrow = tid >> 2, rch = tid & 3;
     const bf16_t* krsrc = KR + (rowbase + rrow) * 32 + rch * 8;
     const int rdst = rrow * KP + 128 + rch * 16;
-    u32x4 kreg, vreg, rreg = {0u, 0u, 0u, 0u};
-#define MLA_LOADT(t) do { kreg = *(const u32x4*)(kvsrc + (size_t)(t) * 65536); vreg = *(const u32x4*)(kvsrc + (size_t)(t) * 65536 + 64); if (tid < 256) rreg = *(const u32x4*)(krsrc + (size_t)(t) * 2048); } while (0)
-#define MLA_STORET(s) do { *(LAS u32x4*)(lds + (s) * MLA_STAGE + kdst) = kreg; *(LAS u32x4*)(lds + (s) * MLA_STAGE + vdst) = vreg; if (tid < 256) *(LAS u32x4*)(lds + (s) * MLA_STAGE + rdst) = rreg; } while (0)
+    u32x4 kreg0, kreg1, vreg0, vreg1, rreg;
+#define MLA_LOADT(t2) do { const bf16_t* p_ = kvsrc + (size_t)(t2) * 131072; kreg0 = *(const u32x4*)(p_); vreg0 = *(const u32x4*)(p_ + 64); kreg1 = *(const u32x4*)(p_ + 65536); vreg1 = *(const u32x4*)(p_ + 65536 + 64); rreg = *(const u32x4*)(krsrc + (size_t)(t2) * 4096); } while (0)
+#define MLA_STORET(s_) do { LAS unsigned char* b_ = lds + (s_) * MLA_STAGE2; *(LAS u32x4*)(b_ + kdst) = kreg0; *(LAS u32x4*)(b_ + kdst + 64 * KP) = kreg1; *(LAS u32x4*)(b_ + vdst) = vreg0; *(LAS u32x4*)(b_ + vdst + 8192) = vreg1; *(LAS u32x4*)(b_ + rdst) = rreg; } while (0)
     MLA_LOADT(0); MLA_STORET(0); __syncthreads();
-    float mx = 0.f, l = 0.f; f32x16 o0 = {}, o1 = {}, negm = {};
+    float mx = 0.f, l = 0.f; f32x16 o0 = zero16(), o1 = zero16(), negm = zero16();
     const int ka = r * KP + hi * 16;
-    const int va = MLA_KB + ((lane >> 4) & 1) * 32 + (lane & 3) * 8 + (4 * hi + ((lane & 15) >> 2)) * 64;
-    for (int t = 0; t < NT; ++t) {
-        const int st = t & 1; const bool more = (t + 1 < NT);
-        if (more) MLA_LOADT(t + 1);
+    const int va = MLA_KB2 + ((lane >> 4) & 1) * 32 + (lane & 3) * 8 + (4 * hi + ((lane & 15) >> 2)) * 64;
+    for (int t2 = 0; t2 < NT2; ++t2) {
+        const int st = t2 & 1; const bool more = (t2 + 1 < NT2);
+        if (more) MLA_LOADT(t2 + 1);
+#pragma unroll
+        for (int hh = 0; hh < 2; ++hh) {
+        const int t = 2 * t2 + hh;
         const int jb = t - (NT - 4);
         const bool active = (jb < 0) || (64 * jb <= wid * 32 + 31);
         if (active) {
-            const LAS unsigned char* Ks = lds + st * MLA_STAGE;
+            const LAS unsigned char* Ks = lds + st * MLA_STAGE2 + hh * 64 * KP;
             f32x16 p0, p1;
 #pragma unroll
             for (int ks = 0; ks < 6; ++ks) {
@@ -367,7 +388,7 @@
             for (int i = 0; i < 16; ++i) { p0[i] = __builtin_amdgcn_exp2f(p0[i]); p1[i] = __builtin_amdgcn_exp2f(p1[i]); sa += p0[i]; sb2 += p1[i]; }
             l += sa + sb2;
             const bf16x8 pw0 = packp(p0, 0), pw1 = packp(p0, 8), pw2 = packp(p1, 0), pw3 = packp(p1, 8);
-            const LAS unsigned char* vp = Ks + va;
+            const LAS unsigned char* vp = lds + st * MLA_STAGE2 + hh * 8192 + va;
             o0 = __builtin_amdgcn_mfma_f32_32x32x16_bf16(vfrag(vp), pw0, o0, 0, 0, 0);
             o1 = __builtin_amdgcn_mfma_f32_32x32x16_bf16(vfrag(vp + 4096), pw0, o1, 0, 0, 0);
             o0 = __builtin_amdgcn_mfma_f32_32x32x16_bf16(vfrag(vp + 1024), pw1, o0, 0, 0, 0);
@@ -377,6 +398,7 @@
             o0 = __builtin_amdgcn_mfma_f32_32x32x16_bf16(vfrag(vp + 3072), pw3, o0, 0, 0, 0);
             o1 = __builtin_amdgcn_mfma_f32_32x32x16_bf16(vfrag(vp + 4096 + 3072), pw3, o1, 0, 0, 0);
         }
+        }
         if (more) MLA_STORET(st ^ 1);
         __syncthreads();
     }
@@ -425,13 +447,13 @@
     const bf16_t* Vh = SBq + rowbase * 1536 + 1024 + h * 64;
     const int va = ((lane >> 4) & 1) * 32 + (lane & 3) * 8 + (4 * hi + ((lane & 15) >> 2)) * 64;
     const int tq = t0 + r, jd = t0 >> 6;
-    float R = 0.f; f32x16 o0 = {}, o1 = {};
+    float R = 0.f; f32x16 o0 = zero16(), o1 = zero16();
     for (int j = jd; j >= 0; --j) {
 #pragma unroll
         for (int i = 0; i < 8; ++i) { const int row = i * 8 + (lane >> 3), ch = lane & 7;
             const u32x4 v = *(const u32x4*)(Vh + (size_t)(64 * j + row) * 1536 + ch * 8);
             *(LAS u32x4*)(Vs + (ch >> 2) * 4096 + (row >> 3) * 512 + (row & 7) * 64 + (ch & 3) * 16) = v; }
-        f32x16 p0 = {}, p1 = {};
+        f32x16 p0 = zero16(), p1 = zero16();
 #pragma unroll
         for (int ks = 0; ks < 4; ++ks) {
             const bf16x8 a0 = *(const bf16x8*)(Kh + (size_t)(64 * j + r) * 1536 + ks * 16), a1 = *(const bf16x8*)(Kh + (size_t)(64 * j + 32 + r) * 1536 + ks * 16);
@@ -530,12 +552,7 @@
 }
 
 constexpr int NWAVES = 8, NTHR = 512;
-constexpr int M = 4 * SEQ, D = 1024, DFF = 2816, DEPTH = 4;
 constexpr int LDS_BYTES = 147456;
-constexpr size_t MiB = 1u << 20;
-constexpr size_t WS_BAR = 512 * 1024, WS_BAR_BYTES = 16384; constexpr int MISC_OFF = 131072 + 320;
-constexpr size_t WS_STAT = 640 * 1024;
-constexpr size_t WS_SSQ = 0, WS_COS = 1 * MiB, WS_SIN = 1 * MiB + 512 * 1024, WS_W = 2 * MiB, WS_XB = 170 * MiB, WS_H = 234 * MiB, WS_Q = 410 * MiB, WS_END = 458 * MiB;
 constexpr size_t W_FFN = 8650752, W_FFN_D = 5767168, W_EVEN = 69206016, W_EVEN_SZ = 4784128, W_UQ = 2883584, W_UKV = 3473408, W_MOUT = 3735552, W_ODD = W_EVEN + 2 * W_EVEN_SZ, W_ODD_SZ = 4194304, W_COUT = 3145728;
 constexpr float ALPHA = 1.681792830507429f;
 constexpr float LOG2E = 1.4426950408889634f;
@@ -627,50 +644,39 @@
     }
     grid.sync();
 
+#define PH int G = G0, bx = bx0, vcu = vcu0, wave = wave0; unsigned char* ws = ws0; float* out = out0; asm volatile("" : "+s"(G), "+s"(bx), "+s"(vcu), "+s"(wave), "+s"(ws), "+s"(out)); (void)G; (void)bx; (void)vcu; (void)wave; (void)ws; (void)out;
+#define GEMM_PHASE(EPI, Aoff, Boff, N_, K_, ...) do { pg8::Gemm g{(const bf16_t*)(ws + (Aoff)), (const bf16_t*)(ws + WS_W) + (Boff), M, (N_), (K_)}; pg8::StaticOrder S; S.init(M, (N_), G, bx); pg8::EPI E{__VA_ARGS__}; \
+        pg8::gemm_phase<pg8::EPI, pg8::StaticOrder, PG8_ALIGN, PG8_SP2>(lds, g, S, E, wave); } while (0)
     for (int l = 0; l < DEPTH; ++l) {
-        const int j = l >> 1;
         for (int sub = 0; sub < 3; ++sub) {
-            int G = G0, bx = bx0, vcu = vcu0, wave = wave0; unsigned char* ws = ws0; float* out = out0;
-            asm volatile("" : "+s"(G), "+s"(bx), "+s"(vcu), "+s"(wave), "+s"(ws), "+s"(out));
-            const int gw = vcu * NWAVES + wave, NGW = G * NWAVES;
-            float* ssq_q = (float*)(ws + WS_SSQ); float* ssq_kv = ssq_q + M; float* cosT = (float*)(ws + WS_COS); float* sinT = (float*)(ws + WS_SIN);
-            bf16_t* Wc = (bf16_t*)(ws + WS_W); bf16_t* XB = (bf16_t*)(ws + WS_XB); bf16_t* H = (bf16_t*)(ws + WS_H); bf16_t* Qb = (bf16_t*)(ws + WS_Q);
-            bf16_t* SBb = H; bf16_t* CQ = H + (size_t)M * 1536; bf16_t* CKV = CQ + (size_t)M * 768; bf16_t* KR = CKV + (size_t)M * 256; bf16_t* AO = CQ; bf16_t* KVb = XB;
-            bf16_t* Ub = H; bf16_t* GBb = H + (size_t)M * 1024; bf16_t* CA = XB;
+            const int k = l * 3 + sub, j = l >> 1;
             if (sub != 1) {
-                const int lf = l * 2 + (sub >> 1);
-                const bf16_t* wb = Wc + (size_t)lf * W_FFN;
-                { pg8::Gemm g{XB, wb, M, 2 * DFF, D}; pg8::StaticOrder S; S.init(M, 2 * DFF, G, bx); pg8::EpiSwiGLU E{H, DFF};
-                  pg8::gemm_phase<pg8::EpiSwiGLU, pg8::StaticOrder, PG8_ALIGN, PG8_SP2>(lds, g, S, E, wave); }
-                xcd_barrier(xbar);
-                { pg8::Gemm g{H, wb + W_FFN_D, M, D, DFF}; pg8::StaticOrder S; S.init(M, D, G, bx); pg8::EpiResid E{(l == 0 && sub == 0) ? x_in : out, out, (l == 0 && sub == 0) ? nullptr : (const float*)(ws + WS_STAT), ln_g + (size_t)(l * 3 + sub - 1) * D, ln_b + (size_t)(l * 3 + sub - 1) * D, 0.5f};
-                  pg8::gemm_phase<pg8::EpiResid, pg8::StaticOrder, PG8_ALIGN, PG8_SP2>(lds, g, S, E, wave); }
+                const size_t wo = (size_t)(l * 2 + (sub >> 1)) * W_FFN;
+                { PH GEMM_PHASE(EpiSwiGLU, WS_XB, wo, 2 * DFF, D, ws); }
+                xcd_barrier(xbar);
+                { PH GEMM_PHASE(EpiResid, WS_H, wo + W_FFN_D, D, DFF, k == 0 ? x_in : out, out, ws, ln_g, ln_b, k, 0.5f); }
                 xcd_barrier(xbar);
             } else if ((l & 1) == 0) {
-                const bf16_t* wb = Wc + W_EVEN + (size_t)j * W_EVEN_SZ;
-                { pg8::Gemm g{XB, wb, M, 2816, D}; pg8::StaticOrder S; S.init(M, 2816, G, bx); pg8::EpiMixIn E{SBb, CQ, CKV, KR, ssq_q, ssq_kv, cosT, sinT, 0.125f * LOG2E};
-                  pg8::gemm_phase<pg8::EpiMixIn, pg8::StaticOrder, PG8_ALIGN, PG8_SP2>(lds, g, S, E, wave); }
-                xcd_barrier(xbar);
-                { pg8::Gemm g{CQ, wb + W_UQ, M, 768, 768}; pg8::StaticOrder S; S.init(M, 768, G, bx); pg8::EpiQ E{Qb, ssq_q, cosT, sinT, 0.10206207261596575f * LOG2E};
-                  pg8::gemm_phase<pg8::EpiQ, pg8::StaticOrder, PG8_ALIGN, PG8_SP2>(lds, g, S, E, wave); }
-                { pg8::Gemm g{CKV, wb + W_UKV, M, 1024, 256}; pg8::StaticOrder S; S.init(M, 1024, G, G - 1 - bx); pg8::EpiKV E{KVb, ssq_kv};
-                  pg8::gemm_phase<pg8::EpiKV, pg8::StaticOrder, PG8_ALIGN, PG8_SP2>(lds, g, S, E, wave); }
-                xcd_barrier(xbar);
-                for (int i = 0; i * G + vcu < 1024; ++i) { const int L = i * G + vcu, bh = (L & 255) >> 3, s = L & 7, rd = L >> 8, qb = rd == 0 ? s : rd == 1 ? 15 - s : rd == 2 ? 16 + s : 31 - s;
-                    sb_wave(bh >> 3, bh & 7, qb * 256 + wave * 32, SBb, AO, lds + wave * 8192); }
+                const size_t wo = W_EVEN + (size_t)j * W_EVEN_SZ;
+                { PH GEMM_PHASE(EpiMixIn, WS_XB, wo, 2816, D, ws); }
+                xcd_barrier(xbar);
+                { PH GEMM_PHASE(EpiQ, WS_CQ, wo + W_UQ, 768, 768, ws); }
+                { PH bx = G - 1 - bx; GEMM_PHASE(EpiKV, WS_CKV, wo + W_UKV, 1024, 256, ws); }
+                xcd_barrier(xbar);
+                { PH for (int i = 0; i * G + vcu < 1024; ++i) { const int L = i * G + vcu, bh = (L & 255) >> 3, s = L & 7, rd = L >> 8, qb = rd == 0 ? s : rd == 1 ? 15 - s : rd == 2 ? 16 + s : 31 - s;
+                    sb_wave(bh >> 3, bh & 7, qb * 256 + wave * 32, (const bf16_t*)(ws + WS_SB), (bf16_t*)(ws + WS_AO), lds + wave * 8192); } }
                 __syncthreads();
-                for (int i = 0; i * G + vcu < 1024; ++i) { const int L = i * G + vcu, bh = (L & 255) >> 3, s = L & 7, rd = L >> 8, qb = rd == 0 ? s : rd == 1 ? 15 - s : rd == 2 ? 16 + s : 31 - s;
-                    mla_unit(bh >> 3, bh & 7, qb, Qb, KVb, KR, AO, lds, wave); }
-                xcd_barrier(xbar);
-                { pg8::Gemm g{AO, wb + W_MOUT, M, D, D}; pg8::StaticOrder S; S.init(M, D, G, bx); pg8::EpiResid E{out, out, (const float*)(ws + WS_STAT), ln_g + (size_t)(l * 3 + sub - 1) * D, ln_b + (size_t)(l * 3 + sub - 1) * D, 1.0f};
-                  pg8::gemm_phase<pg8::EpiResid, pg8::StaticOrder, PG8_ALIGN, PG8_SP2>(lds, g, S, E, wave); }
+                { PH for (int i = 0; i * G + vcu < 1024; ++i) { const int L = i * G + vcu, bh = (L & 255) >> 3, s = L & 7, rd = L >> 8, qb = rd == 0 ? s : rd == 1 ? 15 - s : rd == 2 ? 16 + s : 31 - s;
+                    mla_unit(bh >> 3, bh & 7, qb, (const bf16_t*)(ws + WS_Q), (const bf16_t*)(ws + WS_KV), (const bf16_t*)(ws + WS_KR), (bf16_t*)(ws + WS_AO), lds, wave); } }
+                xcd_barrier(xbar);
+                { PH GEMM_PHASE(EpiResid, WS_AO, wo + W_MOUT, D, D, out, out, ws, ln_g, ln_b, k, 1.0f); }
                 xcd_barrier(xbar);
             } else {
-                const bf16_t* wb = Wc + W_ODD + (size_t)j * W_ODD_SZ;
-                { pg8::Gemm g{XB, wb, M, 3072, D}; pg8::StaticOrder S; S.init(M, 3072, G, bx); pg8::EpiConvIn E{Ub, GBb};
-                  pg8::gemm_phase<pg8::EpiConvIn, pg8::StaticOrder, PG8_ALIGN, PG8_SP2>(lds, g, S, E, wave); }
-                xcd_barrier(xbar);
-                { const float* cw = conv_w + (size_t)j * 3 * D; const int gt = vcu * NTHR + wave * 64 + fresh_lane(), NGT = G * NTHR;
+                const size_t wo = W_ODD + (size_t)j * W_ODD_SZ;
+                { PH GEMM_PHASE(EpiConvIn, WS_XB, wo, 3072, D, ws); }
+                xcd_barrier(xbar);
+                { PH const bf16_t* Ub = (const bf16_t*)(ws + WS_U); const bf16_t* GBb = (const bf16_t*)(ws + WS_GB); bf16_t* CA = (bf16_t*)(ws + WS_CA);
+                  const float* cw = conv_w + (size_t)j * 3 * D; const int gt = vcu * NTHR + wave * 64 + fresh_lane(), NGT = G * NTHR;
                   for (int idx = gt; idx < M * 128; idx += NGT) { const int row = idx >> 7, c8 = (idx & 127) * 8, t = row & (SEQ - 1);
                     const u32x4 z4 = {0u, 0u, 0u, 0u};
                     const u32x4 u0 = *(const u32x4*)(Ub + (size_t)row * 1024 + c8), u1 = t >= 1 ? *(const u32x4*)(Ub + (size_t)(row - 1) * 1024 + c8) : z4, u2 = t >= 2 ? *(const u32x4*)(Ub + (size_t)(row - 2) * 1024 + c8) : z4;
@@ -683,18 +689,24 @@
                     u32x4 w; w.x = pk2(o[0], o[1]); w.y = pk2(o[2], o[3]); w.z = pk2(o[4], o[5]); w.w = pk2(o[6], o[7]);
                     *(u32x4*)(CA + (size_t)row * 1024 + c8) = w; } }
                 xcd_barrier(xbar);
-                { pg8::Gemm g{CA, wb + W_COUT, M, D, D}; pg8::StaticOrder S; S.init(M, D, G, bx); pg8::EpiResid E{out, out, (const float*)(ws + WS_STAT), ln_g + (size_t)(l * 3 + sub - 1) * D, ln_b + (size_t)(l * 3 + sub - 1) * D, 1.0f};
-                  pg8::gemm_phase<pg8::EpiResid, pg8::StaticOrder, PG8_ALIGN, PG8_SP2>(lds, g, S, E, wave); }
+                { PH GEMM_PHASE(EpiResid, WS_CA, wo + W_COUT, D, D, out, out, ws, ln_g, ln_b, k, 1.0f); }
                 xcd_barrier(xbar);
             }
-            { const int lane = fresh_lane(); const float* gp = ln_g + (size_t)(l * 3 + sub) * D; const float* bp = ln_b + (size_t)(l * 3 + sub) * D;
-              const bool last = (l == DEPTH - 1 && sub == 2); float* stt = (float*)(ws + WS_STAT);
+            { PH const int lane = fresh_lane(), gw = vcu * NWAVES + wave, NGW = G * NWAVES; const float* gp = ln_g + (size_t)k * D; const float* bp = ln_b + (size_t)k * D; asm volatile("" : "+s"(gp), "+s"(bp));
+              const bool last = (k == 3 * DEPTH - 1); float* stt = (float*)(ws + WS_STAT); float* ssq_q = (float*)(ws + WS_SSQ); float* ssq_kv = ssq_q + M; bf16_t* XB = (bf16_t*)(ws + WS_XB);
               f32x4 gv[4], bv[4];
 #pragma unroll
               for (int q = 0; q < 4; ++q) { gv[q] = ((const f32x4*)gp)[lane + 64 * q]; bv[q] = ((const f32x4*)bp)[lane + 64 * q]; }
+              f32x4 nv[4];
+              { const int m0 = gw < M ? gw : 0;
+#pragma unroll
+                  for (int q = 0; q < 4; ++q) nv[q] = ((const f32x4*)(out + (size_t)m0 * D) + lane)[64 * q]; }
               for (int m = gw; m < M; m += NGW) { f32x4* xr = (f32x4*)(out + (size_t)m * D) + lane; f32x4 v[4]; float s = 0.f;
 #pragma unroll
-                for (int q = 0; q < 4; ++q) { v[q] = xr[64 * q]; s += (v[q][0] + v[q][1]) + (v[q][2] + v[q][3]); }
+                for (int q = 0; q < 4; ++q) { v[q] = nv[q]; s += (v[q][0] + v[q][1]) + (v[q][2] + v[q][3]); }
+                if (m + NGW < M) {
+#pragma unroll
+                    for (int q = 0; q < 4; ++q) nv[q] = ((const f32x4*)(out + (size_t)(m + NGW) * D) + lane)[64 * q]; }
                 const float mean = wave_sum(s) * (1.0f / D); float s2 = 0.f;
 #pragma unroll
                 for (int q = 0; q < 4; ++q) { v[q] = v[q] - mean; s2 += (v[q][0] * v[q][0] + v[q][1] * v[q][1]) + (v[q][2] * v[q][2] + v[q][3] * v[q][3]); }
@@ -703,9 +715,11 @@
 #pragma unroll
                 for (int q = 0; q < 4; ++q) { const f32x4 y = v[q] * rstd * gv[q] + bv[q]; if (last) xr[64 * q] = y; u32x2 w; w.x = pk2(y[0], y[1]); w.y = pk2(y[2], y[3]); o8[64 * q] = w; }
                 if (lane == 0) { ssq_q[m] = 0.f; ssq_kv[m] = 0.f; stt[2 * m] = mean; stt[2 * m + 1] = rstd; } } }
-            if (!(l == DEPTH - 1 && sub == 2)) xcd_barrier(xbar);
-        }
-    }
+            if (k != 3 * DEPTH - 1) xcd_barrier(xbar);
+        }
+    }
+#undef PH
+#undef GEMM_PHASE
 }
 
 extern "C" void kernel_launch(void* const* d_in, const int* in_sizes, int n_in, void* d_out, int out_size, void* d_ws, size_t ws_size, hipStream_t stream) {
```
